# Kernel optimization log

Hardware: AMD Instinct MI355X
Metric: run time of the kernel (lower is better)

## Reference

```python
import jax
import jax.numpy as jnp
from jax import lax

D_MODEL = 2048
BATCH = 2
SEQ = 4096
DEPTH = 2

N_MIXERS = 2
ATT_HEADS = 16
ATT_HEAD_DIM = D_MODEL // ATT_HEADS
DILATED_PATTERNS = ((128, 1), (512, 4), (2048, 16))
ATT_BLOCK = 128
LSTM_HEADS = 4
LSTM_V_DIM = D_MODEL // LSTM_HEADS
LSTM_QK_DIM = LSTM_V_DIM // 2
LSTM_QK_WIDTH = LSTM_HEADS * LSTM_QK_DIM
LSTM_IN_WIDTH = 2 * LSTM_QK_WIDTH + 2 * D_MODEL + 2 * LSTM_HEADS
LSTM_CHUNK = 64
LSTM_CONV = 4
FFN_DIM = ((8 * D_MODEL // 3 + 255) // 256) * 256
FFN_CONV = 3
NORM_EPS = 1e-6


def rms_norm(x, g):
    xf = x.astype(jnp.float32)
    y = xf * lax.rsqrt(jnp.mean(xf * xf, axis=-1, keepdims=True) + NORM_EPS)
    return y * g.astype(jnp.float32)


def causal_dwconv(x, w, b):
    K = w.shape[0]
    S = x.shape[1]
    xp = jnp.pad(x, ((0, 0), (K - 1, 0), (0, 0)))
    y = b
    for j in range(K):
        y = y + w[j] * xp[:, j:j + S]
    return y


def dilated_branch(q, k, v, window, dil):
    B, H, S, hd = q.shape
    n_sub = -(-S // dil)
    nb = -(-n_sub // ATT_BLOCK)
    lp = nb * ATT_BLOCK
    pad = lp * dil - S

    def to_blocks(t):
        t = jnp.pad(t, ((0, 0), (0, 0), (0, pad), (0, 0)))
        t = t.reshape(B, H, lp, dil, hd).transpose(0, 1, 3, 2, 4)
        return t.reshape(B, H, dil, nb, ATT_BLOCK, hd)

    def with_prev(t):
        prev = jnp.pad(t[:, :, :, :-1], ((0, 0), (0, 0), (0, 0), (1, 0), (0, 0), (0, 0)))
        return jnp.concatenate([prev, t], axis=4)

    qb = to_blocks(q)
    kb = with_prev(to_blocks(k))
    vb = with_prev(to_blocks(v))
    s = jnp.einsum('bhrnid,bhrnjd->bhrnij', qb, kb)
    i = jnp.arange(ATT_BLOCK)[:, None]
    j = jnp.arange(2 * ATT_BLOCK)[None, :]
    dist = ATT_BLOCK + i - j
    band = (dist >= 0) & (dist <= window // dil)
    has_prev = (jnp.arange(nb) > 0)[:, None, None] | (j >= ATT_BLOCK)[None]
    valid = band[None] & has_prev
    s = jnp.where(valid, s, -jnp.inf)
    mx = jnp.max(s, axis=-1, keepdims=True)
    p = jnp.exp(s - mx)
    den = jnp.sum(p, axis=-1)
    o = jnp.einsum('bhrnij,bhrnjd->bhrnid', p, vb) / den[..., None]
    lse = mx[..., 0] + jnp.log(den)
    o = o.reshape(B, H, dil, lp, hd).transpose(0, 1, 3, 2, 4).reshape(B, H, lp * dil, hd)[:, :, :S]
    lse = lse.reshape(B, H, dil, lp).transpose(0, 1, 3, 2).reshape(B, H, lp * dil)[:, :, :S]
    return o, lse


def dilated_attention(x, norm_g, w_qkv, q_gain, k_gain, w_o):
    B, S, _ = x.shape
    h = rms_norm(x, norm_g).astype(x.dtype)
    z = (h @ w_qkv).reshape(B, S, 3, ATT_HEADS, ATT_HEAD_DIM)
    z = z.astype(jnp.float32).transpose(2, 0, 3, 1, 4)
    q = rms_norm(z[0], q_gain) * (ATT_HEAD_DIM ** -0.5)
    k = rms_norm(z[1], k_gain)
    v = z[2]
    outs = []
    lses = []
    for window, dil in DILATED_PATTERNS:
        o, l = dilated_branch(q, k, v, window, dil)
        outs.append(o)
        lses.append(l)
    wts = jax.nn.softmax(jnp.stack(lses), axis=0)
    o = jnp.einsum('gbhs,gbhsd->bshd', wts, jnp.stack(outs)).reshape(B, S, D_MODEL)
    return o.astype(x.dtype) @ w_o


def mlstm_mixer(x, norm_g, w_in, gate_bias, conv_w, conv_b, head_gain, w_out):
    B, S, _ = x.shape
    H, dk, dv, L = LSTM_HEADS, LSTM_QK_DIM, LSTM_V_DIM, LSTM_CHUNK
    QKW = LSTM_QK_WIDTH
    h = rms_norm(x, norm_g).astype(x.dtype)
    z = h @ w_in
    qk = jax.nn.silu(causal_dwconv(z[..., :2 * QKW], conv_w, conv_b)).astype(jnp.float32)
    q = qk[..., :QKW].reshape(B, S, H, dk).transpose(0, 2, 1, 3)
    k = qk[..., QKW:].reshape(B, S, H, dk).transpose(0, 2, 1, 3) * (dk ** -0.5)
    v = z[..., 2 * QKW:2 * QKW + D_MODEL].astype(jnp.float32).reshape(B, S, H, dv).transpose(0, 2, 1, 3)
    o_gate = jax.nn.sigmoid(z[..., 2 * QKW + D_MODEL:2 * QKW + 2 * D_MODEL].astype(jnp.float32))
    gates = (z[..., 2 * QKW + 2 * D_MODEL:].astype(jnp.float32) + gate_bias.astype(jnp.float32)).transpose(0, 2, 1)
    log_i = gates[:, :H]
    log_f = jax.nn.log_sigmoid(gates[:, H:])
    nc = S // L

    def chunks(t):
        return jnp.moveaxis(t.reshape((B, H, nc, L) + t.shape[3:]), 2, 0)

    causal = jnp.tril(jnp.ones((L, L), dtype=bool))

    def step(carry, inp):
        C, n, m = carry
        qc, kc, vc, lic, lfc = inp
        b = jnp.cumsum(lfc, axis=-1)
        D = jnp.where(causal, b[..., :, None] - b[..., None, :] + lic[..., None, :], -jnp.inf)
        g = b + m[..., None]
        m_t = jnp.maximum(g, jnp.max(D, axis=-1))
        P = jnp.exp(D - m_t[..., None])
        inter = jnp.exp(g - m_t)
        W = P * jnp.einsum('bhld,bhsd->bhls', qc, kc)
        num = inter[..., None] * jnp.einsum('bhld,bhde->bhle', qc, C) + jnp.einsum('bhls,bhse->bhle', W, vc)
        den = inter * jnp.einsum('bhld,bhd->bhl', qc, n) + jnp.sum(W, axis=-1)
        h_c = num / jnp.maximum(jnp.abs(den), jnp.exp(-m_t))[..., None]
        bL = b[..., -1]
        a = bL[..., None] - b + lic
        m_new = jnp.maximum(bL + m, jnp.max(a, axis=-1))
        decay = jnp.exp(bL + m - m_new)
        wts = jnp.exp(a - m_new[..., None])
        C_new = decay[..., None, None] * C + jnp.einsum('bhs,bhsd,bhse->bhde', wts, kc, vc)
        n_new = decay[..., None] * n + jnp.einsum('bhs,bhsd->bhd', wts, kc)
        return (C_new, n_new, m_new), h_c

    init = (jnp.zeros((B, H, dk, dv), jnp.float32), jnp.zeros((B, H, dk), jnp.float32), jnp.zeros((B, H), jnp.float32))
    _, hs = lax.scan(step, init, (chunks(q), chunks(k), chunks(v), chunks(log_i), chunks(log_f)))
    hs = jnp.moveaxis(hs, 0, 2).reshape(B, H, S, dv).transpose(0, 2, 1, 3)
    hs = rms_norm(hs, head_gain.reshape(H, dv)).reshape(B, S, D_MODEL) * o_gate
    return hs.astype(x.dtype) @ w_out


def conv_ffn(x, norm_g, w_up, conv_w, conv_b, w_down):
    h = rms_norm(x, norm_g).astype(x.dtype)
    u = causal_dwconv(h @ w_up, conv_w, conv_b)
    gate = u[..., :FFN_DIM]
    up = u[..., FFN_DIM:]
    return (jax.nn.silu(gate) * up) @ w_down


def setup_inputs(seed: int = 0) -> dict:
    key = jax.random.key(seed)
    ks = jax.random.split(key, 24)
    n_a = (DEPTH + 1) // 2
    n_b = DEPTH // 2
    res = (2 * DEPTH) ** -0.5
    f32 = jnp.float32

    def nrm(k, shape, scale):
        return scale * jax.random.normal(k, shape, f32)

    def gain(k, shape):
        return 1.0 + nrm(k, shape, 0.05)

    def conv_init(k, n, width, ch):
        ident = jnp.zeros((width, ch), f32).at[width - 1].set(1.0)
        return ident[None] + nrm(k, (n, width, ch), 0.3)

    x = jax.random.normal(ks[0], (BATCH, SEQ, D_MODEL), f32)
    lstm_gate_bias = jnp.concatenate([
        nrm(ks[8], (n_b, LSTM_HEADS), 0.1),
        jnp.linspace(3.0, 6.0, LSTM_HEADS, dtype=f32)[None] + nrm(ks[9], (n_b, LSTM_HEADS), 0.1)], axis=1)
    return {
        'x': x,
        'attn_norm': gain(ks[1], (n_a, D_MODEL)),
        'attn_w_qkv': nrm(ks[2], (n_a, D_MODEL, 3 * D_MODEL), D_MODEL ** -0.5),
        'attn_q_gain': gain(ks[3], (n_a, ATT_HEAD_DIM)),
        'attn_k_gain': gain(ks[4], (n_a, ATT_HEAD_DIM)),
        'attn_w_o': nrm(ks[5], (n_a, D_MODEL, D_MODEL), res * D_MODEL ** -0.5),
        'lstm_norm': gain(ks[6], (n_b, D_MODEL)),
        'lstm_w_in': nrm(ks[7], (n_b, D_MODEL, LSTM_IN_WIDTH), D_MODEL ** -0.5),
        'lstm_gate_bias': lstm_gate_bias,
        'lstm_conv_w': conv_init(ks[10], n_b, LSTM_CONV, 2 * LSTM_QK_WIDTH),
        'lstm_conv_b': nrm(ks[11], (n_b, 2 * LSTM_QK_WIDTH), 0.01),
        'lstm_head_gain': gain(ks[12], (n_b, D_MODEL)),
        'lstm_w_out': nrm(ks[13], (n_b, D_MODEL, D_MODEL), res * D_MODEL ** -0.5),
        'ffn_norm': gain(ks[14], (DEPTH, D_MODEL)),
        'ffn_w_up': nrm(ks[15], (DEPTH, D_MODEL, 2 * FFN_DIM), D_MODEL ** -0.5),
        'ffn_conv_w': conv_init(ks[16], DEPTH, FFN_CONV, 2 * FFN_DIM),
        'ffn_conv_b': nrm(ks[17], (DEPTH, 2 * FFN_DIM), 0.01),
        'ffn_w_down': nrm(ks[18], (DEPTH, FFN_DIM, D_MODEL), res * FFN_DIM ** -0.5),
    }


def reference(x, attn_norm, attn_w_qkv, attn_q_gain, attn_k_gain, attn_w_o,
              lstm_norm, lstm_w_in, lstm_gate_bias, lstm_conv_w, lstm_conv_b, lstm_head_gain, lstm_w_out,
              ffn_norm, ffn_w_up, ffn_conv_w, ffn_conv_b, ffn_w_down):
    for i in range(DEPTH):
        j = i // N_MIXERS
        if i % N_MIXERS == 0:
            x = x + dilated_attention(x, attn_norm[j], attn_w_qkv[j], attn_q_gain[j], attn_k_gain[j], attn_w_o[j])
        else:
            x = x + mlstm_mixer(x, lstm_norm[j], lstm_w_in[j], lstm_gate_bias[j], lstm_conv_w[j],
                                lstm_conv_b[j], lstm_head_gain[j], lstm_w_out[j])
        x = x + conv_ffn(x, ffn_norm[i], ffn_w_up[i], ffn_conv_w[i], ffn_conv_b[i], ffn_w_down[i])
    return x
```

## Files before the change

kernel.hip:

```cpp
#include <hip/hip_runtime.h>
#include <cstdio>
#include <cstdint>
#include <cstring>

namespace pg8 {
#define PG8_LAS __attribute__((address_space(3)))
typedef unsigned short bf16_t;
typedef short bf16x8 __attribute__((ext_vector_type(8)));
typedef float f32x4 __attribute__((ext_vector_type(4)));
typedef unsigned u32x4 __attribute__((ext_vector_type(4)));
constexpr int BM = 256, BK = 64, HALF = 128, HTB = HALF * BK * 2  , STAGE_BYTES = 8 * HTB, NXCD = 8, WGM = 8;

__host__ __device__ __forceinline__ int lds_byte(int r, int c) { const int st = (r >> 4) * 2 + (c >> 5), rr = r & 15, cc = c & 31, ob = rr * 64 + cc * 2; return st * 1024 + (ob ^ (((ob >> 9) & 1) << 5)); }
__host__ __device__ __forceinline__ void stage_rc(int b, int& R, int& C) { const int st = b / 1024, sb = b % 1024, swz = sb ^ (((sb >> 9) & 1) << 5); R = (st >> 1) * 16 + swz / 64; C = (st & 1) * 32 + (swz % 64) / 2; }
__host__ __device__ __forceinline__ int perm32(int rho) { const int n = rho >> 4, i = rho & 15; return 8 * (i >> 2) + 4 * n + (i & 3); }

struct Unit { int pm, pn; };
struct Gemm { const bf16_t* A; const bf16_t* Bt; int M, N, K; };

struct StaticOrder {
    int nM, nN, nwg, G, c;
    __host__ __device__ void init(int M, int N, int G_, int c_) { nM = M / BM; nN = N / BM; nwg = nM * nN; G = G_; c = c_; }
    __host__ __device__ void init_tiles(int nM_, int nN_, int G_, int c_) { nM = nM_; nN = nN_; nwg = nM * nN; G = G_; c = c_; }
    __host__ __device__ bool next(int i, Unit& u) const {
        const long L = (long)i * G + c; if (L >= nwg) return false;
        int wgid = (int)L; { const int q = nwg / NXCD, r = nwg % NXCD, xcd = wgid % NXCD, off = wgid / NXCD; wgid = (xcd < r ? xcd * (q + 1) : r * (q + 1) + (xcd - r) * q) + off; }
        const int nig = WGM * nN, gid = wgid / nig, fm = gid * WGM, gsz = (nM - fm) < WGM ? (nM - fm) : WGM;
        u.pm = fm + ((wgid % nig) % gsz); u.pn = (wgid % nig) / gsz; return true;
    }
    __device__ __forceinline__ void a_ready(const Unit&) const {}
    __device__ __forceinline__ void done(const Unit&) const {}
};
__device__ __forceinline__ unsigned cvt_pk_bf16(float lo, float hi) { unsigned r; asm volatile("v_cvt_pk_bf16_f32 %0, %1, %2" : "=v"(r) : "v"(lo), "v"(hi)); return r; }
typedef float f32x2 __attribute__((ext_vector_type(2)));
__device__ __forceinline__ f32x2 gelu_pk(f32x2 v) {
    const f32x2 av = __builtin_elementwise_abs(v), d = av * 0.2316418882f + 1.0f;
    f32x2 t; t.x = __builtin_amdgcn_rcpf(d.x); t.y = __builtin_amdgcn_rcpf(d.y);
    f32x2 q = t * 0.5307027145f + (-0.7265760135f); q = q * t + 0.7107068705f; q = q * t + (-0.142248368f); q = q * t + 0.127414796f; q = q * t;
    const f32x2 s = (v * v) * (-0.72134752044f);
    f32x2 e; e.x = __builtin_amdgcn_exp2f(s.x); e.y = __builtin_amdgcn_exp2f(s.y);
    const f32x2 m = v * (q * e), r = v - m;
    f32x2 o; o.x = v.x < 0.f ? m.x : r.x; o.y = v.y < 0.f ? m.y : r.y; return o;
}

template <int ACT  > struct EpiBf16 {
    static constexpr bool PERM = true, AFTER_DRAIN = false, ACC_INIT = false; static_assert(ACT == 0 || ACT == 1, "EpiBf16: ACT is 0 (none) or 1 (gelu_pk)");
    static __host__ __device__ __forceinline__ int a_row0(int pm) { return pm * BM; }
    static __host__ __device__ __forceinline__ int b_row0(int pn) { return pn * BM; }
    bf16_t* O; int ldc; const float* bias; int split_cols; size_t split_stride; float scale0;
    __device__ __forceinline__ void operator()(const f32x4 (&acc)[2][2][4][2], const Unit& u, int wr, int wc, int fr, int fq, int ui) const {
        const int row0 = u.pm * BM + wr * 64 + fr; int colt = u.pn * BM; bf16_t* base = O;
        float sc = 1.f; if (split_cols) { const int t = colt / split_cols; base += (size_t)t * split_stride; colt -= t * split_cols; if (t == 0) sc = scale0; }
        const int col0 = colt + wc * 32 + 8 * fq, bcol0 = u.pn * BM + wc * 32 + 8 * fq;
        f32x4 bv[2][2];
#pragma unroll
        for (int bj = 0; bj < 2; ++bj)
#pragma unroll
            for (int n = 0; n < 2; ++n) bv[bj][n] = bias ? *(const f32x4*)(bias + bcol0 + bj * HALF + 4 * n) : (f32x4){0.f, 0.f, 0.f, 0.f};
#pragma unroll
        for (int ai = 0; ai < 2; ++ai)
#pragma unroll
            for (int m = 0; m < 4; ++m) { bf16_t* rowp = base + (size_t)(row0 + ai * HALF + m * 16) * ldc + col0;
#pragma unroll
                for (int bj = 0; bj < 2; ++bj) { f32x4 v0 = acc[ai][bj][m][0] + bv[bj][0], v1 = acc[ai][bj][m][1] + bv[bj][1];
                    if (ACT == 1) { f32x2 a = gelu_pk((f32x2){v0[0], v0[1]}), b = gelu_pk((f32x2){v0[2], v0[3]}), c = gelu_pk((f32x2){v1[0], v1[1]}), d = gelu_pk((f32x2){v1[2], v1[3]});
                        v0 = (f32x4){a.x, a.y, b.x, b.y}; v1 = (f32x4){c.x, c.y, d.x, d.y}; }
                    v0 = v0 * sc; v1 = v1 * sc; u32x4 w; w.x = cvt_pk_bf16(v0[0], v0[1]); w.y = cvt_pk_bf16(v0[2], v0[3]); w.z = cvt_pk_bf16(v1[0], v1[1]); w.w = cvt_pk_bf16(v1[2], v1[3]);
                    *(u32x4*)(rowp + bj * HALF) = w; } }
    }
};
template <bool RB_IN, bool RB_OUT, bool WITH_SSQ> struct EpiRes {
    static constexpr bool PERM = true, AFTER_DRAIN = false, ACC_INIT = true;
    static __host__ __device__ __forceinline__ int a_row0(int pm) { return pm * BM; }
    static __host__ __device__ __forceinline__ int b_row0(int pn) { return pn * BM; }
    const void* base; void* out; int ldc; float* ssq;
    static __device__ __forceinline__ f32x4 up2(unsigned lo, unsigned hi) { return (f32x4){__builtin_bit_cast(float, lo << 16), __builtin_bit_cast(float, lo & 0xffff0000u), __builtin_bit_cast(float, hi << 16), __builtin_bit_cast(float, hi & 0xffff0000u)}; }
    __device__ __forceinline__ void init(f32x4 (&acc)[2][2][4][2], const Unit& u, int wr, int wc, int fr, int fq) const {
        const int row0 = u.pm * BM + wr * 64 + fr, col0 = u.pn * BM + wc * 32 + 8 * fq;
#pragma unroll
        for (int ai = 0; ai < 2; ++ai)
#pragma unroll
            for (int m = 0; m < 4; ++m) { const size_t ro = (size_t)(row0 + ai * HALF + m * 16) * ldc + col0;
#pragma unroll
                for (int bj = 0; bj < 2; ++bj) { const size_t o = ro + bj * HALF;
                    if constexpr (RB_IN) { const u32x4 w = *(const u32x4*)((const bf16_t*)base + o); acc[ai][bj][m][0] = up2(w.x, w.y); acc[ai][bj][m][1] = up2(w.z, w.w); }
                    else { acc[ai][bj][m][0] = *(const f32x4*)((const float*)base + o); acc[ai][bj][m][1] = *(const f32x4*)((const float*)base + o + 4); } } }
    }
    __device__ __forceinline__ void operator()(const f32x4 (&acc)[2][2][4][2], const Unit& u, int wr, int wc, int fr, int fq, int ui) const {
        const int row0 = u.pm * BM + wr * 64 + fr, col0 = u.pn * BM + wc * 32 + 8 * fq;
#pragma unroll
        for (int ai = 0; ai < 2; ++ai)
#pragma unroll
            for (int m = 0; m < 4; ++m) { const size_t ro = (size_t)(row0 + ai * HALF + m * 16) * ldc + col0; float q = 0.f;
#pragma unroll
                for (int bj = 0; bj < 2; ++bj) { const size_t o = ro + bj * HALF; const f32x4 v0 = acc[ai][bj][m][0], v1 = acc[ai][bj][m][1];
                    if constexpr (RB_OUT) { u32x4 w; w.x = cvt_pk_bf16(v0[0], v0[1]); w.y = cvt_pk_bf16(v0[2], v0[3]); w.z = cvt_pk_bf16(v1[0], v1[1]); w.w = cvt_pk_bf16(v1[2], v1[3]); *(u32x4*)((bf16_t*)out + o) = w; }
                    else { *(f32x4*)((float*)out + o) = v0; *(f32x4*)((float*)out + o + 4) = v1; }
                    if constexpr (WITH_SSQ) q += ((v0[0] * v0[0] + v0[1] * v0[1]) + (v0[2] * v0[2] + v0[3] * v0[3])) + ((v1[0] * v1[0] + v1[1] * v1[1]) + (v1[2] * v1[2] + v1[3] * v1[3])); }
                if constexpr (WITH_SSQ) { q += __shfl_xor(q, 16); q += __shfl_xor(q, 32); if (fq == 0) ssq[(size_t)(row0 + ai * HALF + m * 16) * 32 + 4 * u.pn + wc] = q; } }
    }
};
struct EpiQKV {
    static constexpr bool PERM = true, AFTER_DRAIN = false, ACC_INIT = false;
    static __host__ __device__ __forceinline__ int a_row0(int pm) { return pm * BM; }
    static __host__ __device__ __forceinline__ int b_row0(int pn) { return pn * BM; }
    bf16_t* O; int ldc; const float* qg; const float* kg; PG8_LAS float* part; float qscale;
    __device__ __forceinline__ void operator()(const f32x4 (&acc)[2][2][4][2], const Unit& u, int wr, int wc, int fr, int fq, int ui) const {
        const int kind = u.pn >> 3;
        const int row0 = u.pm * BM + wr * 64 + fr, col0 = u.pn * BM + wc * 32 + 8 * fq;
        if (kind < 2) {
#pragma unroll
            for (int ai = 0; ai < 2; ++ai)
#pragma unroll
                for (int m = 0; m < 4; ++m)
#pragma unroll
                    for (int bj = 0; bj < 2; ++bj) { const f32x4 a = acc[ai][bj][m][0], b = acc[ai][bj][m][1];
                        float q = ((a[0] * a[0] + a[1] * a[1]) + (a[2] * a[2] + a[3] * a[3])) + ((b[0] * b[0] + b[1] * b[1]) + (b[2] * b[2] + b[3] * b[3]));
                        q += __shfl_xor(q, 16); q += __shfl_xor(q, 32);
                        if (fq == 0) part[((ai * HALF + wr * 64 + m * 16 + fr) * 2 + bj) * 4 + wc] = q; }
        }
        asm volatile("s_waitcnt lgkmcnt(0)" ::: "memory"); __builtin_amdgcn_s_barrier(); asm volatile("" ::: "memory");
        f32x4 g0 = (f32x4){1.f, 1.f, 1.f, 1.f}, g1 = g0;
        if (kind < 2) { const float* gp = (kind == 0 ? qg : kg) + wc * 32 + 8 * fq; g0 = *(const f32x4*)gp; g1 = *(const f32x4*)(gp + 4); }
        const float sc = (kind == 0) ? qscale : 1.f;
#pragma unroll
        for (int ai = 0; ai < 2; ++ai)
#pragma unroll
            for (int m = 0; m < 4; ++m) { bf16_t* rowp = O + (size_t)(row0 + ai * HALF + m * 16) * ldc + col0;
#pragma unroll
                for (int bj = 0; bj < 2; ++bj) { float rs = 1.f;
                    if (kind < 2) { const f32x4 pp = *(const PG8_LAS f32x4*)(part + ((ai * HALF + wr * 64 + m * 16 + fr) * 2 + bj) * 4); rs = sc * __builtin_amdgcn_rsqf(((pp[0] + pp[1]) + (pp[2] + pp[3])) * (1.f / 128.f) + 1e-6f); }
                    const f32x4 v0 = acc[ai][bj][m][0] * g0 * rs, v1 = acc[ai][bj][m][1] * g1 * rs;
                    u32x4 w; w.x = cvt_pk_bf16(v0[0], v0[1]); w.y = cvt_pk_bf16(v0[2], v0[3]); w.z = cvt_pk_bf16(v1[0], v1[1]); w.w = cvt_pk_bf16(v1[2], v1[3]);
                    *(u32x4*)(rowp + bj * HALF) = w; } }
    }
};
__device__ __forceinline__ float dpp_ror1(float v) { return __builtin_bit_cast(float, __builtin_amdgcn_mov_dpp(__builtin_bit_cast(int, v), 0x121, 0xf, 0xf, true)); }
__device__ __forceinline__ float dpp_ror2(float v) { return __builtin_bit_cast(float, __builtin_amdgcn_mov_dpp(__builtin_bit_cast(int, v), 0x122, 0xf, 0xf, true)); }
struct EpiConvGate {
    static constexpr bool PERM = true, AFTER_DRAIN = false, ACC_INIT = false;
    static constexpr int TPS = 17, TSTRIDE = 241, SEQL = 4096, FF = 5632;
    static __host__ __device__ __forceinline__ int a_row0(int pm) { return (pm / TPS) * SEQL + (pm % TPS) * TSTRIDE - 2; }
    static __host__ __device__ __forceinline__ int b_row0(int pn) { return pn * BM; }
    bf16_t* G; const float* cw; const float* cb; PG8_LAS float* tails; const float* ssq;
    __device__ __forceinline__ void operator()(const f32x4 (&acc)[2][2][4][2], const Unit& u, int wr, int wc, int fr, int fq, int ui) const {
        const int wid = wr * 4 + wc, seq = u.pm / TPS, tbase = (u.pm % TPS) * TSTRIDE - 2;
        const int ch0 = 128 * u.pn + 32 * wc + 8 * fq;
        if (fr >= 14) {
#pragma unroll
            for (int ai = 0; ai < 2; ++ai)
#pragma unroll
                for (int bj = 0; bj < 2; ++bj)
#pragma unroll
                    for (int n = 0; n < 2; ++n) *(PG8_LAS f32x4*)(tails + (((wid * 2 + ai) * 2 + (fr - 14)) * 2 + bj) * 32 + fq * 8 + n * 4) = acc[ai][bj][3][n];
        }
        const PG8_LAS float* rsl = tails + 2048 + 256 * ui;
        PG8_LAS float* coef = tails + 2048 + 12 * 256;
        { const int tid_ = threadIdx.x; if (tid_ < 256) { const int a_ = tid_ >> 5, c_ = tid_ & 31;
            const float* src = (a_ < 6 ? cw + (a_ >> 1) * 2 * FF : cb) + (a_ & 1) * FF + 128 * u.pn + 4 * c_;
            *(PG8_LAS f32x4*)(coef + a_ * 128 + 4 * c_) = *(const f32x4*)src; } }
        asm volatile("s_waitcnt lgkmcnt(0)" ::: "memory"); __builtin_amdgcn_s_barrier(); asm volatile("" ::: "memory");
        const bool is15 = (fr == 15), ge14 = (fr >= 14);
#pragma unroll
        for (int ai = 0; ai < 2; ++ai) {
            const bool has_src = !(ai == 0 && wr == 0);
            const int swid = (wr ^ 1) * 4 + wc, sai = (wr == 1) ? ai : ai - 1;
#pragma unroll
            for (int n = 0; n < 2; ++n) {
                f32x4 gv[4];
#pragma unroll
                for (int bj = 0; bj < 2; ++bj) {
                    const PG8_LAS float* cfp = coef + bj * 128 + 32 * wc + 8 * fq + 4 * n;
                    const f32x4 w0 = *(const PG8_LAS f32x4*)cfp, w1 = *(const PG8_LAS f32x4*)(cfp + 256), w2 = *(const PG8_LAS f32x4*)(cfp + 512), bb = *(const PG8_LAS f32x4*)(cfp + 768);
                    f32x4 prev = (f32x4){0.f, 0.f, 0.f, 0.f};
                    if (ge14 && has_src) { prev = *(const PG8_LAS f32x4*)(tails + (((swid * 2 + sai) * 2 + (fr - 14)) * 2 + bj) * 32 + fq * 8 + n * 4);
                        if (ssq) prev = prev * rsl[128 * ai + 64 * wr - 16 + fr]; }
#pragma unroll
                    for (int m = 0; m < 4; ++m) {
                        f32x4 cur = acc[ai][bj][m][n]; if (ssq) cur = cur * rsl[128 * ai + 64 * wr + 16 * m + fr];
                        const int t = tbase + 128 * ai + 64 * wr + 16 * m + fr;
                        f32x4 cv;
#pragma unroll
                        for (int e = 0; e < 4; ++e) {
                            float p1 = dpp_ror1(is15 ? prev[e] : cur[e]), p2 = dpp_ror2(ge14 ? prev[e] : cur[e]);
                            if (ai == 0 && m == 0) { p1 = (t >= 1) ? p1 : 0.f; p2 = (t >= 2) ? p2 : 0.f; }
                            cv[e] = bb[e] + w0[e] * p2 + w1[e] * p1 + w2[e] * cur[e]; }
                        if (bj == 0) {
#pragma unroll
                            for (int e = 0; e < 4; ++e) gv[m][e] = cv[e] * __builtin_amdgcn_rcpf(1.f + __expf(-cv[e]));
                        } else { const f32x4 o = gv[m] * cv; const int rl = 128 * ai + 64 * wr + 16 * m + fr;
                            if (rl >= 2 && rl < 2 + TSTRIDE && t < SEQL) { typedef unsigned u32x2 __attribute__((ext_vector_type(2))); u32x2 w; w.x = cvt_pk_bf16(o[0], o[1]); w.y = cvt_pk_bf16(o[2], o[3]);
                                *(u32x2*)(G + (size_t)(seq * SEQL + t) * FF + ch0 + 4 * n) = w; } }
                        prev = cur;
                    }
                }
            }
        }
    }
};
struct EpiConvGateT {
    static constexpr bool PERM = true, AFTER_DRAIN = false, ACC_INIT = false;
    static constexpr int TPS = 17, TSTRIDE = 241, SEQL = 4096, FF = 5632;
    static __host__ __device__ __forceinline__ int a_row0(int pm) { return pm * BM; }
    static __host__ __device__ __forceinline__ int b_row0(int pn) { return (pn / TPS) * SEQL + (pn % TPS) * TSTRIDE - 2; }
    bf16_t* G; const float* cw; const float* cb; PG8_LAS float* xl;
    __device__ __forceinline__ void operator()(f32x4 (&acc)[2][2][4][2], const Unit& u, int wr, int wc, int fr, int fq, int ui) const {
        const int wid = wr * 4 + wc, lane = fq * 16 + fr, seq = u.pn / TPS, tbase = (u.pn % TPS) * TSTRIDE - 2;
        PG8_LAS unsigned* tails = (PG8_LAS unsigned*)xl; PG8_LAS unsigned short* ob = (PG8_LAS unsigned short*)(xl + 2048) + wid * 512; PG8_LAS float* coef = xl + 4096; const PG8_LAS float* rsl = xl + 5120 + 256 * ui;
#pragma unroll
        for (int bj = 0; bj < 2; ++bj) { const f32x4 r0 = *(const PG8_LAS f32x4*)(rsl + 128 * bj + 32 * wc + 8 * fq), r1 = *(const PG8_LAS f32x4*)(rsl + 128 * bj + 32 * wc + 8 * fq + 4);
#pragma unroll
            for (int ai = 0; ai < 2; ++ai)
#pragma unroll
                for (int m = 0; m < 4; ++m) { acc[ai][bj][m][0] = acc[ai][bj][m][0] * r0; acc[ai][bj][m][1] = acc[ai][bj][m][1] * r1; } }
        if (fq == 3) {
#pragma unroll
            for (int bj = 0; bj < 2; ++bj)
#pragma unroll
                for (int ai = 0; ai < 2; ++ai)
#pragma unroll
                    for (int m = 0; m < 4; ++m) tails[((wid * 2 + bj) * 8 + ai * 4 + m) * 16 + fr] = cvt_pk_bf16(acc[ai][bj][m][1][2], acc[ai][bj][m][1][3]);
        }
        { const int tid_ = threadIdx.x; if (tid_ < 256) { const int a_ = tid_ >> 5, c_ = tid_ & 31, up_ = a_ >> 2, j_ = a_ & 3;
            const float* src = (j_ < 3 ? cw + j_ * 2 * FF : cb) + up_ * FF + 128 * u.pm + 4 * c_;
            *(PG8_LAS f32x4*)(coef + a_ * 128 + 4 * c_) = *(const f32x4*)src; } }
        asm volatile("s_waitcnt lgkmcnt(0)" ::: "memory"); __builtin_amdgcn_s_barrier(); asm volatile("" ::: "memory");
#pragma unroll
        for (int bj = 0; bj < 2; ++bj) {
            const bool has_src = (wc > 0) || (bj == 1);
            const int swid = (wc > 0) ? wid - 1 : wr * 4 + 3, sbj = (wc > 0) ? bj : 0;
            const bool firstgrp = (tbase < 0) && (bj == 0) && (wc == 0) && (fq == 0);
#pragma unroll
            for (int mp = 0; mp < 2; ++mp) {
                unsigned pk[2][2][2];
#pragma unroll
                for (int mq = 0; mq < 2; ++mq) { const int m = 2 * mp + mq;
                    float cv[2][8];
#pragma unroll
                    for (int ai = 0; ai < 2; ++ai) {
                        float sq[8];
#pragma unroll
                        for (int j = 0; j < 8; ++j) sq[j] = acc[ai][bj][m][j >> 2][j & 3];
                        float p6 = __shfl_up(sq[6], 16), p7 = __shfl_up(sq[7], 16);
                        if (fq == 0) { unsigned tv = 0u; if (has_src) tv = tails[((swid * 2 + sbj) * 8 + ai * 4 + m) * 16 + fr];
                            p6 = __builtin_bit_cast(float, tv << 16); p7 = __builtin_bit_cast(float, tv & 0xffff0000u); }
                        if (firstgrp) { sq[0] = 0.f; sq[1] = 0.f; }
                        const PG8_LAS float* cf = coef + ai * 512 + 64 * wr + 16 * m + fr; const float w0 = cf[0], w1 = cf[128], w2 = cf[256], bb = cf[384];
                        cv[ai][0] = bb + w0 * p6 + w1 * p7 + w2 * sq[0];
                        cv[ai][1] = bb + w0 * p7 + w1 * sq[0] + w2 * sq[1];
#pragma unroll
                        for (int j = 2; j < 8; ++j) cv[ai][j] = bb + w0 * sq[j - 2] + w1 * sq[j - 1] + w2 * sq[j];
                    }
                    float o[8];
#pragma unroll
                    for (int j = 0; j < 8; ++j) o[j] = cv[0][j] * __builtin_amdgcn_rcpf(1.f + __expf(-cv[0][j])) * cv[1][j];
#pragma unroll
                    for (int n = 0; n < 2; ++n) { pk[mq][n][0] = cvt_pk_bf16(o[4 * n], o[4 * n + 1]); pk[mq][n][1] = cvt_pk_bf16(o[4 * n + 2], o[4 * n + 3]); }
                }
#pragma unroll
                for (int n = 0; n < 2; ++n) {
#pragma unroll
                    for (int mq = 0; mq < 2; ++mq) {
                        ob[(4 * fq + 0) * 32 + 16 * mq + fr] = (unsigned short)(pk[mq][n][0] & 0xffffu); ob[(4 * fq + 1) * 32 + 16 * mq + fr] = (unsigned short)(pk[mq][n][0] >> 16);
                        ob[(4 * fq + 2) * 32 + 16 * mq + fr] = (unsigned short)(pk[mq][n][1] & 0xffffu); ob[(4 * fq + 3) * 32 + 16 * mq + fr] = (unsigned short)(pk[mq][n][1] >> 16); }
                    asm volatile("s_waitcnt lgkmcnt(0)" ::: "memory");
                    { const int trow = lane >> 2, chunk = lane & 3; const u32x4 v = *(const PG8_LAS u32x4*)(ob + trow * 32 + chunk * 8);
                      const int tl = 128 * bj + 32 * wc + 8 * (trow >> 2) + 4 * n + (trow & 3), t = tbase + tl;
                      asm volatile("s_waitcnt lgkmcnt(0)" ::: "memory");
                      if (tl >= 2 && tl < 2 + TSTRIDE && t < SEQL) *(u32x4*)(G + (size_t)(seq * SEQL + t) * FF + 128 * u.pm + 64 * wr + 32 * mp + 8 * chunk) = v; }
                }
            }
        }
    }
};
template <class Epi, class Sched, bool ALIGN_EPI = false, bool SP2 = false>
__device__ __forceinline__ void gemm_phase(PG8_LAS unsigned char* lds, const Gemm g, const Sched& S, const Epi& E) {
    const int tid = threadIdx.x, wid = __builtin_amdgcn_readfirstlane(tid >> 6), lane = tid & 63, wr = wid >> 2, wc = wid & 3, fr = lane & 15, fq = lane >> 4;
    const int K = g.K, nt = K / BK;
    unsigned voffA[2], voffB[2];
#pragma unroll
    for (int i = 0; i < 2; ++i) { int R, C; stage_rc(tid * 16 + i * 8192, R, C); const int Rb = Epi::PERM ? ((R & ~31) + perm32(R & 31)) : R;
        voffA[i] = (unsigned)(R * K + C) * 2u; voffB[i] = (unsigned)(Rb * K + C) * 2u; }
    const size_t kstep = (size_t)(BK * 2);
    const size_t hstep = (size_t)HALF * K * 2;
    const size_t tstep = 2 * hstep;
    const unsigned ldsw = (unsigned)wid * 1024u;
    const int aoff = lds_byte(wr * 64 + fr, fq * 8), boff = lds_byte(wc * 32 + fr, fq * 8);
#define PG8_SA(b, h) (((b) * 2 + (h)) * HTB)
#define PG8_SB(b, h) ((4 + (b) * 2 + (h)) * HTB)
#define PG8_STAGE(bufoff, gbase, voff) do { _Pragma("unroll") for (int _i = 0; _i < 2; ++_i) \
        __builtin_amdgcn_global_load_lds((const unsigned*)((const char*)(gbase) + (voff)[_i]), (PG8_LAS unsigned*)(lds + (bufoff) + ldsw + _i * 8192), 16, 0, 0); } while (0)
#define PG8_LDA(dst, b, h) do { _Pragma("unroll") for (int m = 0; m < 4; ++m) _Pragma("unroll") for (int k = 0; k < 2; ++k) dst[m][k] = *(const PG8_LAS bf16x8*)(lds + PG8_SA(b, h) + aoff + m * 2048 + k * 1024); } while (0)
#define PG8_LDB(dst, b, h) do { _Pragma("unroll") for (int n = 0; n < 2; ++n) _Pragma("unroll") for (int k = 0; k < 2; ++k) dst[n][k] = *(const PG8_LAS bf16x8*)(lds + PG8_SB(b, h) + boff + n * 2048 + k * 1024); } while (0)
#define PG8_MMA(ai, bj, At, Bt) do { __builtin_amdgcn_s_setprio(1); _Pragma("unroll") for (int m = 0; m < 4; ++m) _Pragma("unroll") for (int n = 0; n < 2; ++n) _Pragma("unroll") for (int k = 0; k < 2; ++k) \
        acc[ai][bj][m][n] = __builtin_amdgcn_mfma_f32_16x16x32_bf16(Bt[n][k], At[m][k], acc[ai][bj][m][n], 0, 0, 0); __builtin_amdgcn_s_setprio(0); } while (0)
#define PG8_WAIT_V(n) asm volatile("s_waitcnt vmcnt(" #n ")" ::: "memory")
#define PG8_WAIT_L(n) asm volatile("s_waitcnt lgkmcnt(" #n ")" ::: "memory")
#define PG8_BAR __builtin_amdgcn_s_barrier()
#define PG8_SCHED __builtin_amdgcn_sched_barrier(0)
    Unit cur, nxt; int ui = 0;
    if (!S.next(0, cur)) return;
    f32x4 acc[2][2][4][2];
    if constexpr (Epi::ACC_INIT) E.init(acc, cur, wr, wc, fr, fq); else {
#pragma unroll
    for (int a = 0; a < 2; ++a)
#pragma unroll
        for (int b = 0; b < 2; ++b)
#pragma unroll
            for (int m = 0; m < 4; ++m)
#pragma unroll
                for (int n = 0; n < 2; ++n) acc[a][b][m][n] = (f32x4){0.f, 0.f, 0.f, 0.f}; }
    bf16x8 At[4][2], B0[2][2], B1[2][2];
    const char* cA = (const char*)g.A + (long)Epi::a_row0(cur.pm) * (long)(K * 2); const char* cB = (const char*)g.Bt + (long)Epi::b_row0(cur.pn) * (long)(K * 2);
    S.a_ready(cur);
    if constexpr (SP2) {
        PG8_STAGE(PG8_SB(0, 0), cB, voffB); PG8_STAGE(PG8_SB(0, 1), cB + hstep, voffB); PG8_STAGE(PG8_SA(0, 0), cA, voffA); PG8_STAGE(PG8_SA(0, 1), cA + hstep, voffA);
        if (wr == 1) PG8_BAR;
        PG8_WAIT_V(2); PG8_BAR;
        PG8_STAGE(PG8_SB(1, 0), cB + kstep, voffB); PG8_STAGE(PG8_SA(1, 0), cA + kstep, voffA); PG8_STAGE(PG8_SB(1, 1), cB + hstep + kstep, voffB);
        PG8_WAIT_V(6); PG8_BAR;
    } else {
        PG8_STAGE(PG8_SB(0, 0), cB, voffB); PG8_STAGE(PG8_SA(0, 0), cA, voffA); PG8_STAGE(PG8_SB(0, 1), cB + hstep, voffB); PG8_STAGE(PG8_SA(0, 1), cA + hstep, voffA);
        if (wr == 1) PG8_BAR;
        PG8_WAIT_V(4); PG8_BAR;
        PG8_STAGE(PG8_SB(1, 0), cB + kstep, voffB); PG8_STAGE(PG8_SA(1, 0), cA + kstep, voffA); PG8_STAGE(PG8_SB(1, 1), cB + hstep + kstep, voffB);
        PG8_WAIT_V(6); PG8_BAR;
    }
    for (;;) {
        const bool has_next = S.next(ui + 1, nxt);
        const char* nA = has_next ? (const char*)g.A + (long)Epi::a_row0(nxt.pm) * (long)(K * 2) : cA; const char* nB = has_next ? (const char*)g.Bt + (long)Epi::b_row0(nxt.pn) * (long)(K * 2) : cB;
        for (int t = 0; t < nt; t += 2) {
            const bool last = (t == nt - 2);
            const char* a1 = cA + (size_t)(t + 1) * kstep;
            const char* a2 = last ? nA : cA + (size_t)(t + 2) * kstep; const char* b2 = last ? nB : cB + (size_t)(t + 2) * kstep;
            const char* a3 = a2 + kstep; const char* b3 = b2 + kstep;
            if (last && has_next) S.a_ready(nxt);
            if constexpr (SP2) {
            PG8_LDB(B0, 0, 0); PG8_LDB(B1, 0, 1); PG8_SCHED; PG8_LDA(At, 0, 0); PG8_STAGE(PG8_SA(1, 1), a1 + hstep, voffA);
            PG8_WAIT_V(8); PG8_WAIT_L(0); PG8_BAR; PG8_MMA(0, 0, At, B0); PG8_MMA(0, 1, At, B1); PG8_BAR; PG8_SCHED;
            PG8_LDA(At, 0, 1); PG8_STAGE(PG8_SB(0, 0), b2, voffB); PG8_STAGE(PG8_SB(0, 1), b2 + hstep, voffB); PG8_STAGE(PG8_SA(0, 0), a2, voffA);
            PG8_WAIT_V(8); PG8_WAIT_L(0); PG8_BAR; PG8_MMA(1, 0, At, B0); PG8_MMA(1, 1, At, B1); PG8_BAR; PG8_SCHED;
            PG8_LDB(B0, 1, 0); PG8_LDB(B1, 1, 1); PG8_SCHED; PG8_LDA(At, 1, 0); PG8_STAGE(PG8_SA(0, 1), a2 + hstep, voffA);
            PG8_WAIT_V(8); PG8_WAIT_L(0); PG8_BAR; PG8_MMA(0, 0, At, B0); PG8_MMA(0, 1, At, B1); PG8_BAR; PG8_SCHED;
            PG8_LDA(At, 1, 1); PG8_STAGE(PG8_SB(1, 0), b3, voffB); PG8_STAGE(PG8_SB(1, 1), b3 + hstep, voffB); PG8_STAGE(PG8_SA(1, 0), a3, voffA);
            PG8_WAIT_V(8); PG8_WAIT_L(0); PG8_BAR; PG8_MMA(1, 0, At, B0); PG8_MMA(1, 1, At, B1); PG8_BAR; PG8_SCHED;
            } else {
            PG8_LDB(B0, 0, 0); PG8_SCHED; PG8_LDA(At, 0, 0); PG8_STAGE(PG8_SA(1, 1), a1 + hstep, voffA);
            PG8_WAIT_L(8); PG8_BAR; PG8_WAIT_L(0); PG8_MMA(0, 0, At, B0); PG8_BAR; PG8_SCHED;
            PG8_LDB(B1, 0, 1); PG8_STAGE(PG8_SB(0, 0), b2, voffB);
            PG8_BAR; PG8_WAIT_L(0); PG8_MMA(0, 1, At, B1); PG8_BAR;
            PG8_LDA(At, 0, 1); PG8_STAGE(PG8_SA(0, 0), a2, voffA);
            PG8_BAR; PG8_WAIT_L(0); PG8_MMA(1, 0, At, B0); PG8_BAR; PG8_SCHED;
            PG8_STAGE(PG8_SB(0, 1), b2 + hstep, voffB);
            PG8_WAIT_V(6); PG8_BAR; PG8_MMA(1, 1, At, B1); PG8_BAR;
            PG8_LDB(B0, 1, 0); PG8_SCHED; PG8_LDA(At, 1, 0); PG8_STAGE(PG8_SA(0, 1), a2 + hstep, voffA);
            PG8_WAIT_L(8); PG8_BAR; PG8_WAIT_L(0); PG8_MMA(0, 0, At, B0); PG8_BAR; PG8_SCHED;
            PG8_LDB(B1, 1, 1); PG8_STAGE(PG8_SB(1, 0), b3, voffB);
            PG8_BAR; PG8_WAIT_L(0); PG8_MMA(0, 1, At, B1); PG8_BAR;
            PG8_LDA(At, 1, 1); PG8_STAGE(PG8_SA(1, 0), a3, voffA);
            PG8_BAR; PG8_WAIT_L(0); PG8_MMA(1, 0, At, B0); PG8_BAR; PG8_SCHED;
            PG8_STAGE(PG8_SB(1, 1), b3 + hstep, voffB);
            PG8_WAIT_V(6); PG8_BAR; PG8_MMA(1, 1, At, B1); PG8_BAR;
            }
        }
        if constexpr (ALIGN_EPI) { if (wr == 0) PG8_BAR; }
        if constexpr (!Epi::AFTER_DRAIN) { E(acc, cur, wr, wc, fr, fq, ui); S.done(cur); }
        if (!has_next) break;
        if constexpr (Epi::ACC_INIT) E.init(acc, nxt, wr, wc, fr, fq); else {
#pragma unroll
        for (int a = 0; a < 2; ++a)
#pragma unroll
            for (int b = 0; b < 2; ++b)
#pragma unroll
                for (int m = 0; m < 4; ++m)
#pragma unroll
                    for (int n = 0; n < 2; ++n) acc[a][b][m][n] = (f32x4){0.f, 0.f, 0.f, 0.f}; }
        cur = nxt; cA = nA; cB = nB; ++ui;
        if constexpr (ALIGN_EPI) { if (wr == 1) PG8_BAR; }
    }
    PG8_WAIT_V(0);
    if constexpr (!ALIGN_EPI) { if (wr == 0) PG8_BAR; }
    PG8_BAR;
    if constexpr (Epi::AFTER_DRAIN) { E.fused(acc, cur, wr, wc, fr, fq, lds, wid, lane); S.done(cur); }
#undef PG8_SA
#undef PG8_SB
#undef PG8_STAGE
#undef PG8_LDA
#undef PG8_LDB
#undef PG8_MMA
#undef PG8_WAIT_V
#undef PG8_WAIT_L
#undef PG8_BAR
#undef PG8_SCHED
}
}

constexpr int BATCH = 2, SEQ = 4096, DM = 2048, MROWS = BATCH * SEQ;
constexpr int AH = 16, AHD = 128, NQKV = 3 * DM;
constexpr int LH = 4, LDV = 512, LDK = 256, QKW = 1024, INW = 6152, INW_MAIN = 6144;
constexpr int FFN = 5632, FFN2 = 2 * FFN;
constexpr float NORM_EPS = 1e-6f;

typedef unsigned short bf16;
typedef unsigned v4u __attribute__((ext_vector_type(4)));
typedef unsigned v2u __attribute__((ext_vector_type(2)));
typedef float f32x4 __attribute__((ext_vector_type(4)));
typedef float f32x2 __attribute__((ext_vector_type(2)));
#define LAS __attribute__((address_space(3)))

__device__ __forceinline__ unsigned f2bf(float f) { unsigned u = __builtin_bit_cast(unsigned, f); return (u + 0x7fffu + ((u >> 16) & 1u)) >> 16; }
__device__ __forceinline__ unsigned pk2(float lo, float hi) { unsigned r; asm("v_cvt_pk_bf16_f32 %0, %1, %2" : "=v"(r) : "v"(lo), "v"(hi)); return r; }
template <int N> __device__ __forceinline__ float dpp_ror(float v) { return __builtin_bit_cast(float, __builtin_amdgcn_mov_dpp(__builtin_bit_cast(int, v), 0x120 + N, 0xf, 0xf, true)); }
__device__ __forceinline__ float row16_sum(float v) { v += dpp_ror<1>(v); v += dpp_ror<2>(v); v += dpp_ror<4>(v); v += dpp_ror<8>(v); return v; }
__device__ __forceinline__ float bf2f(unsigned short b) { return __builtin_bit_cast(float, (unsigned)b << 16); }
__device__ __forceinline__ float bflo(unsigned w) { return __builtin_bit_cast(float, w << 16); }
__device__ __forceinline__ float bfhi(unsigned w) { return __builtin_bit_cast(float, w & 0xffff0000u); }
__device__ __forceinline__ float wave_sum(float v) {
#pragma unroll
    for (int o = 1; o < 64; o <<= 1) v += __shfl_xor(v, o);
    return v;
}
__device__ __forceinline__ float sigmoidf_(float x) { return __builtin_amdgcn_rcpf(1.f + __expf(-x)); }
__device__ __forceinline__ float siluf_(float x) { return x * __builtin_amdgcn_rcpf(1.f + __expf(-x)); }

constexpr size_t MiB = 1u << 20;
constexpr size_t WS_CTL = 0;
constexpr size_t WS_WQKV = 1 * MiB;
constexpr size_t WS_WO   = WS_WQKV + (size_t)NQKV * DM * 2;
constexpr size_t WS_WIN  = WS_WO + (size_t)DM * DM * 2;
constexpr size_t WS_WOUT = WS_WIN + (size_t)INW_MAIN * DM * 2;
constexpr size_t WS_WUP  = WS_WOUT + (size_t)DM * DM * 2;
constexpr size_t WS_WDN  = WS_WUP + 2 * (size_t)FFN2 * DM * 2;
constexpr size_t WS_HN   = WS_WDN + 2 * (size_t)DM * FFN * 2;
constexpr size_t WS_G    = WS_HN + (size_t)MROWS * DM * 2;
constexpr size_t WS_R    = WS_G + (size_t)MROWS * FFN * 2;
constexpr size_t WS_QKV  = WS_R;
constexpr size_t WS_O    = WS_QKV + (size_t)MROWS * NQKV * 2;
constexpr size_t WS_QKC  = WS_O + (size_t)MROWS * DM * 2;
constexpr size_t WS_HS   = WS_QKC + (size_t)MROWS * DM * 2;
constexpr size_t WS_U    = WS_R;
constexpr size_t WS_REND = WS_HS + (size_t)MROWS * DM * 4;
static_assert(WS_U + (size_t)MROWS * FFN2 * 2 <= WS_REND, "U overlay");
constexpr size_t WS_GATES = WS_REND;
constexpr size_t WS_SU   = WS_GATES + (size_t)MROWS * 8 * 4;
constexpr size_t WS_SM   = WS_SU + 8 * SEQ * 4;
constexpr size_t WS_SE   = WS_SM + 8 * SEQ * 4;
constexpr size_t WS_NST  = WS_SE + 8 * SEQ * 4;
constexpr size_t WS_CST  = WS_NST + 8 * 64 * 256 * 4;
constexpr size_t WS_SSQ  = WS_CST + (size_t)8 * 64 * 17 * 16384;
constexpr size_t WS_GWT  = WS_SSQ + (size_t)MROWS * 32 * 4;
constexpr size_t WS_XR   = WS_HS;
constexpr size_t WS_END  = WS_GWT + (size_t)DM * 8 * 4;
static_assert(WS_END <= 738000000, "workspace");

__device__ __forceinline__ void transpose_load(const float* W, int ldn, int nblk, int item, int lane, f32x4 (&v)[8]) {
    const int kb = item / nblk, nb = item % nblk, k0 = 64 * kb, n0 = 32 * nb;
#pragma unroll
    for (int i = 0; i < 8; ++i) v[i] = *(const f32x4*)(W + (size_t)(k0 + 8 * i + (lane >> 3)) * ldn + n0 + 4 * (lane & 7));
}
__device__ __forceinline__ void transpose_store(const f32x4 (&v)[8], int K, int nblk, bf16* WT, LAS float* scr, int item, int lane, bool gate_perm, const LAS float* kgain) {
    const int kb = item / nblk, nb = item % nblk, k0 = 64 * kb, n0 = 32 * nb;
    const int r0 = !gate_perm ? n0 : (n0 < FFN ? (n0 / 128) * 256 + (n0 % 128) : ((n0 - FFN) / 128) * 256 + 128 + ((n0 - FFN) % 128));
#pragma unroll
    for (int i = 0; i < 8; ++i) { LAS float* d = scr + (8 * i + (lane >> 3)) * 33 + 4 * (lane & 7); d[0] = v[i][0]; d[1] = v[i][1]; d[2] = v[i][2]; d[3] = v[i][3]; }
    asm volatile("s_waitcnt lgkmcnt(0)" ::: "memory");
    const int c = lane & 7;
    f32x4 ga = (f32x4){1.f, 1.f, 1.f, 1.f}, gb = ga;
    if (kgain) { ga = *(const LAS f32x4*)(kgain + k0 + 8 * c); gb = *(const LAS f32x4*)(kgain + k0 + 8 * c + 4); }
#pragma unroll
    for (int j = 0; j < 4; ++j) { const int n = (lane >> 3) + 8 * j; const LAS float* s = scr + (8 * c) * 33 + n;
        v4u o; o.x = pk2(s[0 * 33] * ga[0], s[1 * 33] * ga[1]); o.y = pk2(s[2 * 33] * ga[2], s[3 * 33] * ga[3]); o.z = pk2(s[4 * 33] * gb[0], s[5 * 33] * gb[1]); o.w = pk2(s[6 * 33] * gb[2], s[7 * 33] * gb[3]);
        *(v4u*)(WT + (size_t)(r0 + n) * K + k0 + 8 * c) = o; }
    asm volatile("s_waitcnt lgkmcnt(0)" ::: "memory");
}

#define XB_TMO      128
#define XB_XCNT(j)  (256  + 64 * (j))
#define XB_XSUB(j)  (1280 + 64 * (j))
#define XB_XGEN(j)  (2304 + 64 * (j))
#define XB_TOP      3328
#define XB_TOPGEN   3392
#define XCD_BAR_WORDS 3456
#define XB_SPIN_CAP (1u << 18)

__device__ __forceinline__ unsigned xb_ld(unsigned* p)              { return __hip_atomic_load(p, __ATOMIC_RELAXED, __HIP_MEMORY_SCOPE_AGENT); }
__device__ __forceinline__ unsigned xb_add(unsigned* p, unsigned v) { return __hip_atomic_fetch_add(p, v, __ATOMIC_RELAXED, __HIP_MEMORY_SCOPE_AGENT); }
__device__ __forceinline__ unsigned xb_xcc_id() { return (unsigned)__builtin_amdgcn_s_getreg((3 << 11) | 20) & 0xFu; }
#define XB_SPIN(cond, bar) do { unsigned _sp = 0; while (cond) { __builtin_amdgcn_s_sleep(1); \
    if ((++_sp & 255u) == 0u) { if (xb_ld(&(bar)[XB_TMO])) break; if (_sp > XB_SPIN_CAP) { atomicAdd(&(bar)[XB_TMO], 1u); break; } } } } while (0)

struct XcdBarrier {
    unsigned* bar; unsigned x;
    volatile LAS unsigned* st;
};

__device__ __forceinline__ XcdBarrier xcd_barrier_post(unsigned* bar, volatile LAS unsigned* st) {
    XcdBarrier b; b.bar = bar; b.x = xb_xcc_id(); b.st = st;
    if (threadIdx.x == 0) (void)xb_add(&bar[XB_XCNT(b.x)], 1u);
    return b;
}
__device__ __forceinline__ void xcd_barrier_complete(unsigned* bar, unsigned x, unsigned& nloc, unsigned& nx) {
    const unsigned G = gridDim.x * gridDim.y * gridDim.z;
    unsigned sum, cnt, mine, sp = 0u;
    for (;;) {
        sum = 0u; cnt = 0u; mine = 0u;
#pragma unroll
        for (unsigned j = 0; j < 16; ++j) { const unsigned c = xb_ld(&bar[XB_XCNT(j)]); sum += c; cnt += (c > 0u) ? 1u : 0u; mine = (j == x) ? c : mine; }
        if (sum == G) break;
        __builtin_amdgcn_s_sleep(1);
        if ((++sp & 255u) == 0u) { if (xb_ld(&bar[XB_TMO])) break; if (sp > XB_SPIN_CAP) { atomicAdd(&bar[XB_TMO], 1u); break; } }
    }
    nloc = mine > 0u ? mine : 1u; nx = cnt > 0u ? cnt : 1u;
}

__device__ __forceinline__ void xcd_barrier(const XcdBarrier& b) {
    asm volatile("s_waitcnt vmcnt(0)" ::: "memory");
    __syncthreads();
    if (threadIdx.x == 0) {
        unsigned* bar = b.bar;
        __builtin_amdgcn_s_waitcnt(0);
        unsigned nloc = b.st[0], nx = b.st[1];
        if (nloc == 0u) { xcd_barrier_complete(bar, b.x, nloc, nx); b.st[0] = nloc; b.st[1] = nx; }
        const unsigned old = xb_add(&bar[XB_XSUB(b.x)], 1u);
        const unsigned gen = old / nloc;
        if (old + 1u == (gen + 1u) * nloc) {
            __builtin_amdgcn_fence(__ATOMIC_RELEASE, "agent");
            asm volatile("s_waitcnt vmcnt(0)" ::: "memory");
            const unsigned og = xb_add(&bar[XB_TOP], 1u);
            const unsigned tg = og / nx;
            if (og + 1u == (tg + 1u) * nx) xb_add(&bar[XB_TOPGEN], 1u);
            else XB_SPIN(xb_ld(&bar[XB_TOPGEN]) == tg, bar);
            __builtin_amdgcn_fence(__ATOMIC_ACQUIRE, "agent");
            xb_add(&bar[XB_XGEN(b.x)], 1u);
            asm volatile("s_waitcnt vmcnt(0)" ::: "memory");
        } else {
            XB_SPIN(xb_ld(&bar[XB_XGEN(b.x)]) == gen, bar);
            __builtin_amdgcn_fence(__ATOMIC_ACQUIRE, "agent");
            asm volatile("s_waitcnt vmcnt(0)" ::: "memory");
        }
    }
    __syncthreads();
}


constexpr int NWAVES = 8, NTHREADS = 512;
constexpr int RING_BYTES = 131072;
constexpr int MISC_OFF = 163840 - 256;
constexpr int LDS_BYTES = 163840;
constexpr int CW_BAR = 4096;
constexpr size_t CTL_ZERO_BYTES = 64 * 1024;

struct Args { const float* in[18]; float* out; unsigned char* ws; int ph_lo, ph_hi; };

struct Frame {
    LAS unsigned char* lds; int tid, lane, wave, vcu, G;
};

__device__ __forceinline__ void p_convert(const Frame& F, const float* W, bf16* WT, int K, int ldn, int N, bool gate_perm = false, int rank = 0, int nranks = 0, const float* kgain = nullptr) {
    LAS float* scr = (LAS float*)(F.lds + F.wave * 16384);
    if (nranks == 0) { nranks = F.G; rank = F.vcu; }
    if (rank < 0 || rank >= nranks) return;
    const int gw = rank * NWAVES + F.wave, NGW = nranks * NWAVES;
    const int nblk = N / 32, items = (K / 64) * nblk;
    const LAS float* kgl = nullptr;
    if (kgain) { LAS float* gl = (LAS float*)(F.lds + NWAVES * 16384); __syncthreads();
        for (int i = F.tid; i < K / 4; i += NTHREADS) *(LAS f32x4*)(gl + 4 * i) = *(const f32x4*)(kgain + 4 * i);
        __syncthreads(); kgl = gl; }
    f32x4 cur[8], nxt[8];
    if (gw < items) transpose_load(W, ldn, nblk, gw, F.lane, nxt);
    for (int it = gw; it < items; it += NGW) {
#pragma unroll
        for (int i = 0; i < 8; ++i) cur[i] = nxt[i];
        if (it + NGW < items) transpose_load(W, ldn, nblk, it + NGW, F.lane, nxt);
        transpose_store(cur, K, nblk, WT, scr, it, F.lane, gate_perm, kgl);
    }
}

__device__ __forceinline__ void p_pack_gates(const Frame& F, const float* w_in, float* gwt) {
    for (int id = F.vcu * NTHREADS + F.tid; id < DM * 2; id += F.G * NTHREADS) { const int k = id >> 1, hf = id & 1; *(f32x4*)(gwt + k * 8 + hf * 4) = *(const f32x4*)(w_in + (size_t)k * INW + INW_MAIN + hf * 4); }
}
template <bool XBF> __device__ __forceinline__ int nrm_idx(int q, int lane) { return XBF ? 2 * (64 * (q >> 1) + lane) + (q & 1) : 64 * q + lane; }
template <bool XBF> __device__ __forceinline__ f32x4 nrm_ld(const void* x, size_t row, int q, int lane) {
    if constexpr (XBF) { const v2u w = ((const v2u*)((const bf16*)x + row * DM))[nrm_idx<XBF>(q, lane)]; return (f32x4){bflo(w.x), bfhi(w.x), bflo(w.y), bfhi(w.y)}; }
    else return ((const f32x4*)((const float*)x + row * DM))[nrm_idx<XBF>(q, lane)];
}
template <bool XBF> __device__ __forceinline__ void p_rmsnorm(const Frame& F, const void* x, const float* g, bf16* hn, const float* w_in, const float* gate_bias, float* gates) {
    const int gw = F.vcu * NWAVES + F.wave, NGW = F.G * NWAVES, lane = F.lane;
    LAS float* gwl = (LAS float*)F.lds;
    if (w_in) { __syncthreads();
#pragma unroll
        for (int i = 0; i < 8; ++i) { const int id = F.tid + NTHREADS * i, k = id >> 1; *(LAS f32x4*)(gwl + (k >> 3) * 68 + (k & 7) * 8 + (id & 1) * 4) = *(const f32x4*)(w_in + id * 4); }
        __syncthreads(); }
    f32x4 gg[8], nx[8];
#pragma unroll
    for (int j = 0; j < 8; ++j) gg[j] = ((const f32x4*)g)[nrm_idx<XBF>(j, lane)];
    if (gw < MROWS) {
#pragma unroll
        for (int j = 0; j < 8; ++j) nx[j] = nrm_ld<XBF>(x, (size_t)gw, j, lane); }
    for (int row = gw; row < MROWS; row += NGW) {
        f32x4 v[8]; float s = 0.f;
#pragma unroll
        for (int j = 0; j < 8; ++j) { v[j] = nx[j]; s += (v[j].x * v[j].x + v[j].y * v[j].y) + (v[j].z * v[j].z + v[j].w * v[j].w); }
        if (row + NGW < MROWS) {
#pragma unroll
            for (int j = 0; j < 8; ++j) nx[j] = nrm_ld<XBF>(x, (size_t)(row + NGW), j, lane); }
        const float rstd = 1.f / sqrtf(wave_sum(s) * (1.f / DM) + NORM_EPS);
#pragma unroll
        for (int j = 0; j < 8; ++j) v[j] = v[j] * rstd * gg[j];
        if constexpr (XBF) { v4u* o16 = (v4u*)(hn + (size_t)row * DM) + lane;
#pragma unroll
            for (int jj = 0; jj < 4; ++jj) { v4u w; w.x = pk2(v[2 * jj].x, v[2 * jj].y); w.y = pk2(v[2 * jj].z, v[2 * jj].w); w.z = pk2(v[2 * jj + 1].x, v[2 * jj + 1].y); w.w = pk2(v[2 * jj + 1].z, v[2 * jj + 1].w); o16[64 * jj] = w; } }
        else {
            const bool odd = lane & 1; bf16* ob_ = hn + (size_t)row * DM;
#pragma unroll
            for (int jj = 0; jj < 4; ++jj) { const unsigned a0 = pk2(v[2 * jj].x, v[2 * jj].y), a1 = pk2(v[2 * jj].z, v[2 * jj].w), b0 = pk2(v[2 * jj + 1].x, v[2 * jj + 1].y), b1 = pk2(v[2 * jj + 1].z, v[2 * jj + 1].w);
                const unsigned s0 = odd ? a0 : b0, s1 = odd ? a1 : b1;
                const unsigned r0 = (unsigned)__builtin_amdgcn_mov_dpp((int)s0, 0xB1, 0xf, 0xf, true), r1 = (unsigned)__builtin_amdgcn_mov_dpp((int)s1, 0xB1, 0xf, 0xf, true);
                v4u w; if (odd) { w.x = r0; w.y = r1; w.z = b0; w.w = b1; } else { w.x = a0; w.y = a1; w.z = r0; w.w = r1; }
                *(v4u*)(ob_ + 4 * (64 * (2 * jj + (odd ? 1 : 0)) + (lane & ~1))) = w; } }
        if (w_in) {
            float acc[8];
#pragma unroll
            for (int q = 0; q < 8; ++q) acc[q] = 0.f;
#pragma unroll
            for (int j = 0; j < 8; ++j) { asm volatile("" ::: "memory");
#pragma unroll
                for (int e = 0; e < 4; ++e) { const int k = 4 * nrm_idx<XBF>(j, lane) + e; const LAS float* wp = gwl + (k >> 3) * 68 + (k & 7) * 8; const f32x4 a = *(const LAS f32x4*)wp, b = *(const LAS f32x4*)(wp + 4); const float hv = v[j][e];
                    acc[0] += hv * a.x; acc[1] += hv * a.y; acc[2] += hv * a.z; acc[3] += hv * a.w; acc[4] += hv * b.x; acc[5] += hv * b.y; acc[6] += hv * b.z; acc[7] += hv * b.w; } }
#pragma unroll
            for (int q = 0; q < 8; ++q) acc[q] = wave_sum(acc[q]);
            if (lane < 8) { float r = acc[0];
#pragma unroll
                for (int q = 1; q < 8; ++q) r = (lane == q) ? acc[q] : r;
                gates[(size_t)row * 8 + lane] = r + gate_bias[lane]; }
        }
    }
}

__device__ __forceinline__ void unpack8(const v4u v, float (&f)[8]) { f[0] = bflo(v.x); f[1] = bfhi(v.x); f[2] = bflo(v.y); f[3] = bfhi(v.y); f[4] = bflo(v.z); f[5] = bfhi(v.z); f[6] = bflo(v.w); f[7] = bfhi(v.w); }
__device__ __forceinline__ void p_lstm_conv(const Frame& F, const bf16* z, const float* cw, const float* cb, bf16* qk) {
    constexpr int NCH = DM / 8, SEGR = 16, NSEG = MROWS / SEGR;
    const int total = NCH * NSEG, stride = F.G * NTHREADS;
    for (int item = F.vcu * NTHREADS + F.tid; item < total; item += stride) {
        const int cc = item % NCH, seg = item / NCH, c = 8 * cc, r0 = seg * SEGR, t0 = r0 & (SEQ - 1);
        float w[4][8], bb[8];
        { const f32x4 b0 = *(const f32x4*)(cb + c), b1 = *(const f32x4*)(cb + c + 4);
#pragma unroll
          for (int e = 0; e < 4; ++e) { bb[e] = b0[e]; bb[4 + e] = b1[e]; }
#pragma unroll
          for (int j = 0; j < 4; ++j) { const f32x4 w0 = *(const f32x4*)(cw + j * DM + c), w1 = *(const f32x4*)(cw + j * DM + c + 4);
#pragma unroll
              for (int e = 0; e < 4; ++e) { w[j][e] = w0[e]; w[j][4 + e] = w1[e]; } } }
        const float sc = (c >= QKW) ? 0.0625f : 1.f;
        float x3[8], x2[8], x1[8];
#pragma unroll
        for (int e = 0; e < 8; ++e) { x3[e] = 0.f; x2[e] = 0.f; x1[e] = 0.f; }
        if (t0 > 0) { unpack8(*(const v4u*)(z + (size_t)(r0 - 3) * INW_MAIN + c), x3); unpack8(*(const v4u*)(z + (size_t)(r0 - 2) * INW_MAIN + c), x2); unpack8(*(const v4u*)(z + (size_t)(r0 - 1) * INW_MAIN + c), x1); }
#pragma unroll 4
        for (int r = 0; r < SEGR; ++r) {
            float x0[8]; unpack8(*(const v4u*)(z + (size_t)(r0 + r) * INW_MAIN + c), x0);
            float o[8];
#pragma unroll
            for (int e = 0; e < 8; ++e) { const float a = bb[e] + w[0][e] * x3[e] + w[1][e] * x2[e] + w[2][e] * x1[e] + w[3][e] * x0[e]; o[e] = siluf_(a) * sc; x3[e] = x2[e]; x2[e] = x1[e]; x1[e] = x0[e]; }
            v4u ow; ow.x = pk2(o[0], o[1]); ow.y = pk2(o[2], o[3]); ow.z = pk2(o[4], o[5]); ow.w = pk2(o[6], o[7]);
            *(v4u*)(qk + (size_t)(r0 + r) * DM + c) = ow;
        }
    }
}

typedef short bf16x8 __attribute__((ext_vector_type(8)));
typedef short s16x4 __attribute__((ext_vector_type(4)));
typedef float f32x16 __attribute__((ext_vector_type(16)));
typedef __attribute__((address_space(3))) const unsigned char* lds_cptr;
__device__ __forceinline__ s16x4 vtr(lds_cptr p) { return __builtin_bit_cast(s16x4, __builtin_amdgcn_ds_read_tr16_b64_v4i16((__attribute__((address_space(3))) s16x4*)p)); }
__device__ __forceinline__ bf16x8 cat8(s16x4 lo, s16x4 hi) { return (bf16x8){lo[0], lo[1], lo[2], lo[3], hi[0], hi[1], hi[2], hi[3]}; }

constexpr int NSL = 17;
constexpr size_t CST_SLICE = 16384;
constexpr int L2_KSTR = 576, L2_KBUF = 64 * L2_KSTR;
constexpr int L2_VBUF = 64 * 64;

__device__ __forceinline__ float log_sigmoidf_(float x) { return (x >= 0.f) ? -log1pf(__expf(-x)) : x - log1pf(__expf(x)); }
__device__ __forceinline__ void p_lstm_scan2(const Frame& F, const float* gates, float* U, float* Mx, float* E) {
    if (F.vcu >= 8) return;
    const int bh = F.vcu, b = bh >> 2, h = bh & 3, tid = F.tid, lane = F.lane, w = F.wave, t0 = tid * 8;
    LAS float* wsum = (LAS float*)F.lds; LAS float* wmax = wsum + 8;
    const float* gb = gates + (size_t)(b * SEQ + t0) * 8;
    float lf[8], li[8];
#pragma unroll
    for (int i = 0; i < 8; ++i) { lf[i] = gb[i * 8 + 4 + h]; li[i] = gb[i * 8 + h]; }
    float s = 0.f;
#pragma unroll
    for (int i = 0; i < 8; ++i) { lf[i] = log_sigmoidf_(lf[i]); s += lf[i]; }
    float inc = s;
#pragma unroll
    for (int o = 1; o < 64; o <<= 1) { const float y = __shfl_up(inc, o); if (lane >= o) inc += y; }
    __syncthreads();
    if (lane == 63) wsum[w] = inc;
    __syncthreads();
    float base = 0.f;
#pragma unroll
    for (int q = 0; q < 8; ++q) base += (q < w) ? wsum[q] : 0.f;
    float Fc = base + inc - s, lm = -INFINITY; float u[8], Fv[8];
#pragma unroll
    for (int i = 0; i < 8; ++i) { Fc += lf[i]; Fv[i] = Fc; u[i] = li[i] - Fc; lm = fmaxf(lm, u[i]); }
    float pm = lm;
#pragma unroll
    for (int o = 1; o < 64; o <<= 1) { const float y = __shfl_up(pm, o); if (lane >= o) pm = fmaxf(pm, y); }
    if (lane == 63) wmax[w] = pm;
    __syncthreads();
    float mm = __shfl_up(pm, 1); if (lane == 0) mm = 0.f;
#pragma unroll
    for (int q = 0; q < 8; ++q) mm = fmaxf(mm, (q < w) ? wmax[q] : 0.f);
    mm = fmaxf(mm, 0.f);
#pragma unroll
    for (int i = 0; i < 8; ++i) { mm = fmaxf(mm, u[i]); U[bh * SEQ + t0 + i] = u[i]; Mx[bh * SEQ + t0 + i] = mm; E[bh * SEQ + t0 + i] = __expf(-(Fv[i] + mm)); }
    __syncthreads();
}

constexpr int S2_KSTR = 320, S2_KBUF = 64 * S2_KSTR;
constexpr int S2_VSTR = 192, S2_VBUF = 64 * S2_VSTR;
constexpr int S2_NWG = 128;
__device__ __forceinline__ void p_lstm_state(const Frame& F, const bf16* qk, const bf16* z, const float* U, const float* Mx, unsigned char* cst, float* nst) {
    const int item = F.vcu; if (item >= S2_NWG) return;
    const int bh = item >> 4, dkh = (item >> 3) & 1, dvp = item & 7, b = bh >> 2, h = bh & 3;
    const int tid = F.tid, lane = F.lane, w = F.wave, hi = lane >> 5, g1 = (lane >> 4) & 1, q4 = (lane & 15) >> 2, p4 = lane & 3, kbk = w & 3, vbk = w >> 2;
    LAS unsigned char* kb0 = F.lds; LAS unsigned char* vb0 = F.lds + 2 * S2_KBUF;
    const size_t rbase = (size_t)b * SEQ;
    const bf16* kg = qk + rbase * DM + QKW + h * LDK + 128 * dkh;
    const bf16* vg = z + rbase * INW_MAIN + 2 * QKW + h * LDV + 64 * dvp;
    const float* Ub = U + bh * SEQ; const float* Mb = Mx + bh * SEQ;
    const bool donorm = (dvp == 0);
    f32x16 acc;
#pragma unroll
    for (int r = 0; r < 16; ++r) acc[r] = 0.f;
    v4u kreg[4][2]; v4u vreg[4];
    LAS float* wtl = (LAS float*)(F.lds + 2 * S2_KBUF + 2 * S2_VBUF); LAS float* decl = wtl + SEQ; LAS float* nl = decl + 64;
    __syncthreads();
#pragma unroll
    for (int i = 0; i < 8; ++i) { const int t = tid + 512 * i; wtl[t] = __expf(Ub[t] - Mb[(t & ~63) + 63]); }
    if (tid < 64) decl[tid] = __expf((tid > 0 ? Mb[tid * 64 - 1] : 0.f) - Mb[tid * 64 + 63]);
    const int krow = tid >> 4, kch = tid & 15, vrow = tid >> 3, vch = tid & 7, nd = tid & 127, ntq = tid >> 7;
    float nacc = 0.f;
#define L2_LOAD(c, sl) do { const int t0_ = (c) * 64; \
        _Pragma("unroll") for (int i_ = 0; i_ < 2; ++i_) kreg[sl][i_] = *(const v4u*)(kg + (size_t)(t0_ + krow + 32 * i_) * DM + kch * 8); \
        vreg[sl] = *(const v4u*)(vg + (size_t)(t0_ + vrow) * INW_MAIN + vch * 8); } while (0)
#define L2_STORE(sl, buf, c_) do { \
        _Pragma("unroll") for (int i_ = 0; i_ < 2; ++i_) *(LAS v4u*)(kb0 + (buf) * S2_KBUF + (krow + 32 * i_) * S2_KSTR + kch * 16) = kreg[sl][i_]; \
        { const float wt_ = wtl[(c_) * 64 + vrow]; v4u o_; const v4u vr_ = vreg[sl]; \
            o_.x = pk2(bflo(vr_.x) * wt_, bfhi(vr_.x) * wt_); o_.y = pk2(bflo(vr_.y) * wt_, bfhi(vr_.y) * wt_); o_.z = pk2(bflo(vr_.z) * wt_, bfhi(vr_.z) * wt_); o_.w = pk2(bflo(vr_.w) * wt_, bfhi(vr_.w) * wt_); \
            *(LAS v4u*)(vb0 + (buf) * S2_VBUF + vrow * S2_VSTR + vch * 16) = o_; } } while (0)
    const int koff = (8 * hi + q4) * S2_KSTR + (32 * kbk + 16 * g1 + 4 * p4) * 2;
    const int voff = (8 * hi + q4) * S2_VSTR + (32 * vbk + 16 * g1 + 4 * p4) * 2;
    unsigned char* cdst = cst + ((size_t)(bh * 64) * NSL + (2 * dvp + vbk)) * CST_SLICE + ((size_t)((4 * dkh + kbk) * 2) * 64 + lane) * 16;
    float* ndst = nst + (size_t)(bh * 64) * LDK + 128 * dkh + nd;
    __syncthreads();
    L2_LOAD(0, 0); L2_LOAD(1, 1); L2_LOAD(2, 2); L2_LOAD(3, 3);
    L2_STORE(0, 0, 0);
    __syncthreads();
#define L2_CSTORE(c_) do { unsigned char* d = cdst + (size_t)(c_) * NSL * CST_SLICE; \
          _Pragma("unroll") for (int s_ = 0; s_ < 2; ++s_) { v4u o; o.x = pk2(acc[8 * s_ + 0], acc[8 * s_ + 1]); o.y = pk2(acc[8 * s_ + 2], acc[8 * s_ + 3]); o.z = pk2(acc[8 * s_ + 4], acc[8 * s_ + 5]); o.w = pk2(acc[8 * s_ + 6], acc[8 * s_ + 7]); \
              *(v4u*)(d + s_ * 1024) = o; } } while (0)
#define L2_ITER(c, sl, sln) do { \
        const float decay = decl[c]; \
        if (donorm) { nl[(((c) & 1) * 4 + ntq) * 128 + nd] = nacc; \
            if ((c) > 0 && tid < 128) { const LAS float* np_ = nl + ((((c) - 1) & 1) * 4) * 128 + tid; ndst[(size_t)((c) - 1) * LDK] = (np_[0] + np_[128]) + (np_[256] + np_[384]); } \
            float np = 0.f; const LAS unsigned char* kr_ = kb0 + ((c) & 1) * S2_KBUF + (16 * ntq) * S2_KSTR + nd * 2; const LAS float* wr_ = wtl + (c) * 64 + 16 * ntq; \
            _Pragma("unroll") for (int t_ = 0; t_ < 16; ++t_) np += wr_[t_] * bf2f(*(const LAS unsigned short*)(kr_ + t_ * S2_KSTR)); \
            nacc = nacc * decay + np; } \
        _Pragma("unroll") for (int r = 0; r < 16; ++r) acc[r] *= decay; \
        { lds_cptr kp = (lds_cptr)(kb0 + ((c) & 1) * S2_KBUF + koff); lds_cptr vp = (lds_cptr)(vb0 + ((c) & 1) * S2_VBUF + voff); \
          _Pragma("unroll") for (int ks = 0; ks < 4; ++ks) { \
              const bf16x8 a = cat8(vtr(kp + ks * 16 * S2_KSTR), vtr(kp + ks * 16 * S2_KSTR + 4 * S2_KSTR)); \
              const bf16x8 bb = cat8(vtr(vp + ks * 16 * S2_VSTR), vtr(vp + ks * 16 * S2_VSTR + 4 * S2_VSTR)); \
              acc = __builtin_amdgcn_mfma_f32_32x32x16_bf16(a, bb, acc, 0, 0, 0); } } \
        if ((c) + 1 < 64) { L2_STORE(sln, ((c) + 1) & 1, (c) + 1); } \
        if ((c) + 4 < 64) L2_LOAD((c) + 4, sl); \
        if ((c) + 1 < 64) L2_CSTORE((c) + 1);            \
        asm volatile("s_waitcnt lgkmcnt(0)" ::: "memory"); __builtin_amdgcn_s_barrier(); asm volatile("" ::: "memory"); } while (0)
    L2_CSTORE(0);
    for (int c4 = 0; c4 < 64; c4 += 4) { L2_ITER(c4, 0, 1); L2_ITER(c4 + 1, 1, 2); L2_ITER(c4 + 2, 2, 3); L2_ITER(c4 + 3, 3, 0); }
    if (donorm && tid < 128) { const LAS float* np_ = nl + 4 * 128 + tid; ndst[(size_t)63 * LDK] = (np_[0] + np_[128]) + (np_[256] + np_[384]); }
#undef L2_ITER
#undef L2_CSTORE
#undef L2_LOAD
#undef L2_STORE
}

constexpr int L3_QSTR = 528, L3_VSTR = 1088, L3_WSTR = 144;
constexpr int L3_Q = 0, L3_K = L3_Q + 64 * L3_QSTR, L3_V = L3_K + 64 * L3_QSTR, L3_W = L3_V + 64 * L3_VSTR, L3_SC = L3_W + 64 * L3_WSTR, L3_END = L3_SC + 8192;
__device__ __forceinline__ void p_lstm_out(const Frame& F, const bf16* qk, const bf16* z, const float* U, const float* Mx, const float* E, const unsigned char* cst, const float* nst, const float* hgain, bf16* O) {
    const int tid = F.tid, lane = F.lane, w = F.wave, hi = lane >> 5, g1 = (lane >> 4) & 1, q4 = (lane & 15) >> 2, p4 = lane & 3, l31 = lane & 31;
    LAS unsigned char* lds = F.lds;
    LAS float* sc = (LAS float*)(lds + L3_SC);
    LAS float* uS = sc, *Mrow = sc + 64, *inter = sc + 128, *Erow = sc + 192, *dinv = sc + 256, *nvec = sc + 320, *ssq = sc + 576, *rstdv = sc + 1088;
    for (int item = F.vcu; item < 8 * 64; item += F.G) {
        const int bh = item >> 6, c = item & 63, b = bh >> 2, h = bh & 3, t0 = c * 64;
        const size_t row0 = (size_t)b * SEQ + t0;
        __syncthreads();
        { v4u rq[4], rk[4], rv[8];
#pragma unroll
          for (int i = 0; i < 4; ++i) { const int id = tid + 512 * i, r = id >> 5, ch = id & 31;
              rq[i] = *(const v4u*)(qk + (row0 + r) * DM + h * LDK + ch * 8); rk[i] = *(const v4u*)(qk + (row0 + r) * DM + QKW + h * LDK + ch * 8); }
#pragma unroll
          for (int i = 0; i < 8; ++i) { const int id = tid + 512 * i, r = id >> 6, ch = id & 63; rv[i] = *(const v4u*)(z + (row0 + r) * INW_MAIN + 2 * QKW + h * LDV + ch * 8); }
#pragma unroll
          for (int i = 0; i < 4; ++i) { const int id = tid + 512 * i, r = id >> 5, ch = id & 31;
              *(LAS v4u*)(lds + L3_Q + r * L3_QSTR + ch * 16) = rq[i]; *(LAS v4u*)(lds + L3_K + r * L3_QSTR + ch * 16) = rk[i]; }
#pragma unroll
          for (int i = 0; i < 8; ++i) { const int id = tid + 512 * i, r = id >> 6, ch = id & 63; *(LAS v4u*)(lds + L3_V + r * L3_VSTR + ch * 16) = rv[i]; } }
        if (tid < 64) { const float mr = Mx[bh * SEQ + t0 + tid]; const float mp = (c > 0) ? Mx[bh * SEQ + t0 - 1] : 0.f;
            uS[tid] = U[bh * SEQ + t0 + tid]; Mrow[tid] = mr; inter[tid] = __expf(mp - mr); Erow[tid] = E[bh * SEQ + t0 + tid]; }
        else if (tid < 128) { const int i4 = tid - 64; *(LAS f32x4*)(nvec + 4 * i4) = *(const f32x4*)(nst + (size_t)(bh * 64 + c) * LDK + 4 * i4); }
        __syncthreads();
        { const int rt = w >> 1, i15 = lane & 15, quad = lane >> 4;
#pragma unroll
          for (int cc = 0; cc < 2; ++cc) { const int ct = 2 * (w & 1) + cc;
              pg8::f32x4 sacc = (pg8::f32x4){0.f, 0.f, 0.f, 0.f};
              if (ct <= rt) {
                  const LAS unsigned char* qa = lds + L3_Q + (16 * rt + i15) * L3_QSTR + quad * 16; const LAS unsigned char* ka = lds + L3_K + (16 * ct + i15) * L3_QSTR + quad * 16;
#pragma unroll
                  for (int ks = 0; ks < 8; ++ks) { const bf16x8 a = *(const LAS bf16x8*)(qa + ks * 64), bb = *(const LAS bf16x8*)(ka + ks * 64);
                      sacc = __builtin_amdgcn_mfma_f32_16x16x32_bf16(a, bb, sacc, 0, 0, 0); } }
              const int s_ = 16 * ct + i15; const float us = uS[s_];
#pragma unroll
              for (int e = 0; e < 4; ++e) { const int l_ = 16 * rt + 4 * quad + e; const float wv = (s_ <= l_) ? sacc[e] * __expf(us - Mrow[l_]) : 0.f;
                  *(LAS unsigned short*)(lds + L3_W + l_ * L3_WSTR + s_ * 2) = (unsigned short)f2bf(wv); } } }
        __syncthreads();
        { const int r = tid >> 3, part = tid & 7; const v4u wv = *(const LAS v4u*)(lds + L3_W + r * L3_WSTR + part * 16);
          float rs = (bflo(wv.x) + bfhi(wv.x)) + (bflo(wv.y) + bfhi(wv.y)) + (bflo(wv.z) + bfhi(wv.z)) + (bflo(wv.w) + bfhi(wv.w)); float qn = 0.f;
#pragma unroll
          for (int i = 0; i < 4; ++i) { const v4u qv = *(const LAS v4u*)(lds + L3_Q + r * L3_QSTR + part * 64 + i * 16); const LAS float* np = nvec + part * 32 + i * 8;
              qn += bflo(qv.x) * np[0] + bfhi(qv.x) * np[1] + bflo(qv.y) * np[2] + bfhi(qv.y) * np[3] + bflo(qv.z) * np[4] + bfhi(qv.z) * np[5] + bflo(qv.w) * np[6] + bfhi(qv.w) * np[7]; }
          float den = inter[r] * qn + rs; den += __shfl_xor(den, 1); den += __shfl_xor(den, 2); den += __shfl_xor(den, 4);
          if (part == 0) dinv[r] = 1.f / fmaxf(fabsf(den), Erow[r]); }
        f32x16 acc[2][2];
#pragma unroll
        for (int a = 0; a < 2; ++a)
#pragma unroll
            for (int bq = 0; bq < 2; ++bq)
#pragma unroll
                for (int r = 0; r < 16; ++r) acc[a][bq][r] = 0.f;
        { const unsigned char* cb = cst + ((size_t)(bh * 64 + c) * NSL + 2 * w) * CST_SLICE + (size_t)lane * 16;
          const LAS unsigned char* qa = lds + L3_Q + l31 * L3_QSTR + hi * 8;
          bf16x8 bfr[2][8];
#pragma unroll
          for (int q = 0; q < 4; ++q) { bfr[0][2 * q] = *(const bf16x8*)(cb + q * 1024); bfr[0][2 * q + 1] = *(const bf16x8*)(cb + CST_SLICE + q * 1024); }
#pragma unroll
          for (int gq = 0; gq < 4; ++gq) {
              if (gq < 3) {
#pragma unroll
                  for (int q = 0; q < 4; ++q) { bfr[(gq + 1) & 1][2 * q] = *(const bf16x8*)(cb + (4 * (gq + 1) + q) * 1024); bfr[(gq + 1) & 1][2 * q + 1] = *(const bf16x8*)(cb + CST_SLICE + (4 * (gq + 1) + q) * 1024); } }
#pragma unroll
              for (int q = 0; q < 4; ++q) { const int kk = 4 * gq + q; const bf16x8 b0 = bfr[gq & 1][2 * q], b1 = bfr[gq & 1][2 * q + 1];
                  bf16x8 a[2];
#pragma unroll
                  for (int rt = 0; rt < 2; ++rt) { const s16x4 lo = *(const LAS s16x4*)(qa + rt * 32 * L3_QSTR + kk * 32), hh = *(const LAS s16x4*)(qa + rt * 32 * L3_QSTR + kk * 32 + 16); a[rt] = cat8(lo, hh); }
                  acc[0][0] = __builtin_amdgcn_mfma_f32_32x32x16_bf16(a[0], b0, acc[0][0], 0, 0, 0);
                  acc[0][1] = __builtin_amdgcn_mfma_f32_32x32x16_bf16(a[0], b1, acc[0][1], 0, 0, 0);
                  acc[1][0] = __builtin_amdgcn_mfma_f32_32x32x16_bf16(a[1], b0, acc[1][0], 0, 0, 0);
                  acc[1][1] = __builtin_amdgcn_mfma_f32_32x32x16_bf16(a[1], b1, acc[1][1], 0, 0, 0); }
              __builtin_amdgcn_sched_barrier(0); } }
#pragma unroll
        for (int rt = 0; rt < 2; ++rt)
#pragma unroll
            for (int r = 0; r < 16; ++r) { const float f = inter[32 * rt + (r & 3) + 8 * (r >> 2) + 4 * hi]; acc[rt][0][r] *= f; acc[rt][1][r] *= f; }
        { const LAS unsigned char* wa = lds + L3_W + l31 * L3_WSTR + hi * 16;
          lds_cptr vp = (lds_cptr)(lds + L3_V + (8 * hi + q4) * L3_VSTR + (64 * w + 16 * g1 + 4 * p4) * 2);
#pragma unroll
          for (int ks = 0; ks < 4; ++ks) {
              const bf16x8 a0 = *(const LAS bf16x8*)(wa + ks * 32), a1 = *(const LAS bf16x8*)(wa + 32 * L3_WSTR + ks * 32);
              const bf16x8 b0 = cat8(vtr(vp + ks * 16 * L3_VSTR), vtr(vp + ks * 16 * L3_VSTR + 4 * L3_VSTR));
              const bf16x8 b1 = cat8(vtr(vp + ks * 16 * L3_VSTR + 64), vtr(vp + ks * 16 * L3_VSTR + 4 * L3_VSTR + 64));
              acc[0][0] = __builtin_amdgcn_mfma_f32_32x32x16_bf16(a0, b0, acc[0][0], 0, 0, 0);
              acc[0][1] = __builtin_amdgcn_mfma_f32_32x32x16_bf16(a0, b1, acc[0][1], 0, 0, 0);
              acc[1][0] = __builtin_amdgcn_mfma_f32_32x32x16_bf16(a1, b0, acc[1][0], 0, 0, 0);
              acc[1][1] = __builtin_amdgcn_mfma_f32_32x32x16_bf16(a1, b1, acc[1][1], 0, 0, 0); } }
        __syncthreads();
        { LAS unsigned short* hb = (LAS unsigned short*)(lds + L3_V);
#pragma unroll
          for (int rt = 0; rt < 2; ++rt)
#pragma unroll
              for (int r = 0; r < 16; ++r) { const int l_ = 32 * rt + (r & 3) + 8 * (r >> 2) + 4 * hi; const float dn = dinv[l_];
                  const float x0 = acc[rt][0][r] * dn, x1 = acc[rt][1][r] * dn;
                  const unsigned pw = pk2(x0, x1);
                  hb[l_ * (L3_VSTR / 2) + 64 * w + l31] = (unsigned short)(pw & 0xffffu); hb[l_ * (L3_VSTR / 2) + 64 * w + 32 + l31] = (unsigned short)(pw >> 16);
                  float q2 = x0 * x0 + x1 * x1; q2 += __shfl_xor(q2, 1); q2 += __shfl_xor(q2, 2); q2 += __shfl_xor(q2, 4); q2 += __shfl_xor(q2, 8); q2 += __shfl_xor(q2, 16);
                  if (l31 == 0) ssq[w * 64 + l_] = q2; } }
        __syncthreads();
        if (tid < 64) { float tot = 0.f;
#pragma unroll
            for (int ww = 0; ww < 8; ++ww) tot += ssq[ww * 64 + tid];
            rstdv[tid] = 1.f / sqrtf(tot * (1.f / LDV) + NORM_EPS); }
        __syncthreads();
        { const int ch = tid & 63; const f32x4 ga = *(const f32x4*)(hgain + h * LDV + ch * 8), gb = *(const f32x4*)(hgain + h * LDV + ch * 8 + 4);
#pragma unroll 2
          for (int i = 0; i < 8; ++i) { const int r = (tid >> 6) + 8 * i;
              const v4u ogv = *(const v4u*)(z + (row0 + r) * INW_MAIN + 2 * QKW + DM + h * LDV + ch * 8);
              const v4u hv = *(const LAS v4u*)(lds + L3_V + r * L3_VSTR + ch * 16);
              float hf[8], gf[8]; unpack8(hv, hf); unpack8(ogv, gf);
              const float rstd = rstdv[r];
#pragma unroll
              for (int e = 0; e < 8; ++e) gf[e] = rstd * __builtin_amdgcn_rcpf(1.f + __expf(-gf[e]));
              v4u o; o.x = pk2(hf[0] * ga[0] * gf[0], hf[1] * ga[1] * gf[1]); o.y = pk2(hf[2] * ga[2] * gf[2], hf[3] * ga[3] * gf[3]);
              o.z = pk2(hf[4] * gb[0] * gf[4], hf[5] * gb[1] * gf[5]); o.w = pk2(hf[6] * gb[2] * gf[6], hf[7] * gb[3] * gf[7]);
              *(v4u*)(O + (row0 + r) * DM + h * LDV + ch * 8) = o; } }
    }
    __syncthreads();
}


constexpr int AT_K = 0, AT_V = 65536;
__device__ __forceinline__ void p_attn(const Frame& F, const bf16* qkv, const float* qg, const float* kg, bf16* OG, float* LSE) {
    const int tid = F.tid, lane = F.lane, w = F.wave, i15 = lane & 15, quad = lane >> 4, q4 = i15 >> 2, p4 = lane & 3;
    LAS unsigned char* lds = F.lds;
    int lk[4];
#pragma unroll
    for (int ks = 0; ks < 4; ++ks) lk[ks] = i15 * 256 + (((4 * ks + quad) ^ i15) << 4);
    int lv[8];
    { const int rl = 4 * quad + q4, sw = (rl & 7) << 1, ps = ((p4 & 1) << 1) | (p4 >> 1);
#pragma unroll
      for (int dt = 0; dt < 8; ++dt) lv[dt] = rl * 256 + (((2 * dt + (ps >> 1)) ^ sw) << 4) + 8 * (ps & 1); }
#define AT_NIT(it_) ((F.vcu + F.G * ((it_) / 12)) < 256)
#define AT_DECODE(it_) const int grp_ = F.vcu + F.G * ((it_) / 12), k_ = (it_) % 12, b_ = grp_ >> 7, h_ = (grp_ >> 3) & 15, o_ = grp_ & 7; \
        const int g_ = k_ >> 2, dil_ = (g_ == 0) ? 1 : (g_ == 1) ? 4 : 16; \
        const int res_ = (g_ == 0) ? 0 : (g_ == 1) ? (o_ >> 1) : (2 * o_ + ((k_ - 8) >> 1)), n_ = (g_ == 0) ? (4 * o_ + k_) : (g_ == 1) ? (4 * (o_ & 1) + (k_ - 4)) : (k_ & 1); \
        const bool first_ = (g_ == 2) ? ((k_ & 1) == 0) : ((k_ & 3) == 0); const size_t brow_ = (size_t)b_ * SEQ;
    v4u pkc[4], pvc[4], pkp[4], pvp[4], pq_[4];
#define AT_PRELOAD(it_) do { AT_DECODE(it_) \
        _Pragma("unroll") for (int i = 0; i < 4; ++i) { const int id = tid + 512 * i, j = id >> 4, ch = id & 15; \
            const bf16* src = qkv + (brow_ + (size_t)(128 * n_ + j) * dil_ + res_) * NQKV + DM + h_ * AHD + ch * 8; pkc[i] = *(const v4u*)src; pvc[i] = *(const v4u*)(src + DM); } \
        if (first_ && n_ > 0) { _Pragma("unroll") for (int i = 0; i < 4; ++i) { const int id = tid + 512 * i, j = id >> 4, ch = id & 15; \
            const bf16* src = qkv + (brow_ + (size_t)(128 * (n_ - 1) + j) * dil_ + res_) * NQKV + DM + h_ * AHD + ch * 8; pkp[i] = *(const v4u*)src; pvp[i] = *(const v4u*)(src + DM); } } \
        { const size_t qrow_ = brow_ + (size_t)(128 * n_ + 16 * w + i15) * dil_ + res_; \
          _Pragma("unroll") for (int ks = 0; ks < 4; ++ks) pq_[ks] = *(const v4u*)(qkv + qrow_ * NQKV + h_ * AHD + 32 * ks + 8 * quad); } } while (0)
    if (AT_NIT(0)) AT_PRELOAD(0);
    for (int it = 0; AT_NIT(it); ++it) {
        AT_DECODE(it)
        const int g = g_, h = h_, n = n_, dil = dil_, res = res_; const size_t brow = brow_;
        const int hcur = (n & 1) * 32768, hprev = 32768 - hcur;
        asm volatile("s_waitcnt lgkmcnt(0)" ::: "memory"); __builtin_amdgcn_s_barrier(); asm volatile("" ::: "memory");
#pragma unroll
        for (int i = 0; i < 4; ++i) { const int id = tid + 512 * i, j = id >> 4, ch = id & 15;
            *(LAS v4u*)(lds + AT_K + hcur + j * 256 + ((ch ^ (j & 15)) << 4)) = pkc[i];
            *(LAS v4u*)(lds + AT_V + hcur + j * 256 + ((ch ^ ((j & 7) << 1)) << 4)) = pvc[i]; }
        if (first_) {
#pragma unroll
            for (int i = 0; i < 4; ++i) { const int id = tid + 512 * i, j = id >> 4, ch = id & 15;
                v4u kv = pkp[i], vvv = pvp[i]; if (n == 0) { kv = (v4u){0u, 0u, 0u, 0u}; vvv = kv; }
                *(LAS v4u*)(lds + AT_K + hprev + j * 256 + ((ch ^ (j & 15)) << 4)) = kv;
                *(LAS v4u*)(lds + AT_V + hprev + j * 256 + ((ch ^ ((j & 7) << 1)) << 4)) = vvv; } }
        const size_t qrow = brow + (size_t)(128 * n + 16 * w + i15) * dil + res;
        bf16x8 qf[4];
#pragma unroll
        for (int ks = 0; ks < 4; ++ks) qf[ks] = __builtin_bit_cast(bf16x8, pq_[ks]);
        asm volatile("s_waitcnt lgkmcnt(0)" ::: "memory"); __builtin_amdgcn_s_barrier(); asm volatile("" ::: "memory");
        if (AT_NIT(it + 1)) AT_PRELOAD(it + 1);
#define AT_TOFF(T) ((((T) < 8) ? hprev : hcur) + ((T) & 7) * 4096)
        pg8::f32x4 st[9];
        { bf16x8 ka[3][4];
#pragma unroll
          for (int ks = 0; ks < 4; ++ks) { ka[0][ks] = *(const LAS bf16x8*)(lds + AT_K + AT_TOFF(w) + lk[ks]); ka[1][ks] = *(const LAS bf16x8*)(lds + AT_K + AT_TOFF(w + 1) + lk[ks]); }
#pragma unroll
          for (int jt = 0; jt < 9; ++jt) { st[jt] = (pg8::f32x4){0.f, 0.f, 0.f, 0.f};
              if (jt < 7) {
#pragma unroll
                  for (int ks = 0; ks < 4; ++ks) ka[(jt + 2) % 3][ks] = *(const LAS bf16x8*)(lds + AT_K + AT_TOFF(w + jt + 2) + lk[ks]); }
              if (n > 0 || w + jt >= 8) {
#pragma unroll
              for (int ks = 0; ks < 4; ++ks) st[jt] = __builtin_amdgcn_mfma_f32_16x16x32_bf16(ka[jt % 3][ks], qf[ks], st[jt], 0, 0, 0); }
              __builtin_amdgcn_sched_barrier(0); } }
        float mx = -INFINITY;
#pragma unroll
        for (int jt = 0; jt < 9; ++jt) { const bool tile_ok = (n > 0) || (w + jt >= 8);
#pragma unroll
            for (int e = 0; e < 4; ++e) { const int dj = 16 * jt + 4 * quad + e - i15;
                const bool ok = tile_ok && (jt != 0 || dj >= 0) && (jt != 8 || dj <= 128);
                const float s = ok ? st[jt][e] : -INFINITY; st[jt][e] = s; mx = fmaxf(mx, s); } }
        mx = fmaxf(mx, __shfl_xor(mx, 16)); mx = fmaxf(mx, __shfl_xor(mx, 32));
        float l = 0.f;
#pragma unroll
        for (int jt = 0; jt < 9; ++jt)
#pragma unroll
            for (int e = 0; e < 4; ++e) { const float p = __builtin_amdgcn_exp2f(st[jt][e] - mx); st[jt][e] = p; l += p; }
        l += __shfl_xor(l, 16); l += __shfl_xor(l, 32);
        pg8::f32x4 ot[8];
#pragma unroll
        for (int dt = 0; dt < 8; ++dt) ot[dt] = (pg8::f32x4){0.f, 0.f, 0.f, 0.f};
        { bf16x8 pb[5];
#pragma unroll
          for (int kk = 0; kk < 5; ++kk) { v4u pw; pw.x = pk2(st[2 * kk][0], st[2 * kk][1]); pw.y = pk2(st[2 * kk][2], st[2 * kk][3]);
              if (kk < 4) { pw.z = pk2(st[2 * kk + 1][0], st[2 * kk + 1][1]); pw.w = pk2(st[2 * kk + 1][2], st[2 * kk + 1][3]); } else { pw.z = 0u; pw.w = 0u; }
              pb[kk] = __builtin_bit_cast(bf16x8, pw); }
          s16x4 vf[3][4][2];
          const int t1last = (w == 7) ? 8 : 9;
#define AT_VLOAD(bt, buf) do { const int kk_ = (bt) >> 1, hf_ = (bt) & 1; const int t0_ = w + 2 * kk_, t1_ = w + ((kk_ < 4) ? (2 * kk_ + 1) : t1last); const int o0_ = AT_TOFF(t0_), o1_ = AT_TOFF(t1_); \
          _Pragma("unroll") for (int d_ = 0; d_ < 4; ++d_) { vf[buf][d_][0] = vtr((lds_cptr)(lds + AT_V + o0_ + lv[4 * hf_ + d_])); vf[buf][d_][1] = vtr((lds_cptr)(lds + AT_V + o1_ + lv[4 * hf_ + d_])); } } while (0)
          AT_VLOAD(0, 0); AT_VLOAD(1, 1);
#pragma unroll
          for (int bt = 0; bt < 10; ++bt) {
              if (bt < 8) AT_VLOAD(bt + 2, (bt + 2) % 3);
              if (n > 0 || w + 2 * (bt >> 1) + 1 >= 8) {
#pragma unroll
              for (int d = 0; d < 4; ++d) ot[4 * (bt & 1) + d] = __builtin_amdgcn_mfma_f32_16x16x32_bf16(cat8(vf[bt % 3][d][0], vf[bt % 3][d][1]), pb[bt >> 1], ot[4 * (bt & 1) + d], 0, 0, 0); }
              __builtin_amdgcn_sched_barrier(0); }
#undef AT_VLOAD
        }
#undef AT_TOFF
        { const float il = 1.f / l; const int hi32 = quad >> 1, ql = quad & 1; bf16* op = OG + ((size_t)g * MROWS + qrow) * DM + h * AHD + 16 * hi32 + 8 * ql;
#pragma unroll
          for (int dp = 0; dp < 4; ++dp) { const unsigned x0 = pk2(ot[2 * dp][0] * il, ot[2 * dp][1] * il), x1 = pk2(ot[2 * dp][2] * il, ot[2 * dp][3] * il);
              const unsigned y0 = pk2(ot[2 * dp + 1][0] * il, ot[2 * dp + 1][1] * il), y1 = pk2(ot[2 * dp + 1][2] * il, ot[2 * dp + 1][3] * il);
              const auto r0 = __builtin_amdgcn_permlane32_swap(x0, y0, false, false), r1 = __builtin_amdgcn_permlane32_swap(x1, y1, false, false);
              v4u o; o.x = r0[0]; o.y = r1[0]; o.z = r0[1]; o.w = r1[1]; *(v4u*)(op + 32 * dp) = o; }
          if (quad == 0) LSE[(qrow * AH + h) * 4 + g] = (mx + __log2f(l)) * 0.6931471805599453f; }
    }
#undef AT_NIT
#undef AT_DECODE
#undef AT_PRELOAD
    __syncthreads();
}
__device__ __forceinline__ void p_attn_combine(const Frame& F, const bf16* OG, const float* LSE, bf16* O) {
    const size_t total = (size_t)MROWS * (DM / 8), stride = (size_t)F.G * NTHREADS;
    for (size_t idx = (size_t)F.vcu * NTHREADS + F.tid; idx < total; idx += stride) {
        const int c8 = (int)(idx & 255), row = (int)(idx >> 8), h = c8 >> 4;
        const f32x4 lv = *(const f32x4*)(LSE + ((size_t)row * AH + h) * 4); const float l0 = lv[0], l1 = lv[1], l2 = lv[2];
        const float m = fmaxf(l0, fmaxf(l1, l2)); float w0 = __expf(l0 - m), w1 = __expf(l1 - m), w2 = __expf(l2 - m); const float inv = 1.f / (w0 + w1 + w2); w0 *= inv; w1 *= inv; w2 *= inv;
        const v4u a = *(const v4u*)(OG + ((size_t)0 * MROWS + row) * DM + c8 * 8), bq = *(const v4u*)(OG + ((size_t)1 * MROWS + row) * DM + c8 * 8), cq = *(const v4u*)(OG + ((size_t)2 * MROWS + row) * DM + c8 * 8);
        v4u o;
        o.x = pk2(w0 * bflo(a.x) + w1 * bflo(bq.x) + w2 * bflo(cq.x), w0 * bfhi(a.x) + w1 * bfhi(bq.x) + w2 * bfhi(cq.x));
        o.y = pk2(w0 * bflo(a.y) + w1 * bflo(bq.y) + w2 * bflo(cq.y), w0 * bfhi(a.y) + w1 * bfhi(bq.y) + w2 * bfhi(cq.y));
        o.z = pk2(w0 * bflo(a.z) + w1 * bflo(bq.z) + w2 * bflo(cq.z), w0 * bfhi(a.z) + w1 * bfhi(bq.z) + w2 * bfhi(cq.z));
        o.w = pk2(w0 * bflo(a.w) + w1 * bflo(bq.w) + w2 * bflo(cq.w), w0 * bfhi(a.w) + w1 * bfhi(bq.w) + w2 * bfhi(cq.w));
        *(v4u*)(O + (size_t)row * DM + c8 * 8) = o;
    }
}

__device__ __forceinline__ void p_gemm_bf16(const Frame& F, const bf16* A, const bf16* Bt, int N, int K, bf16* O) {
    pg8::Gemm g{A, Bt, MROWS, N, K}; pg8::EpiBf16<0> E{O, N, nullptr, 0, 0, 1.f};
    pg8::StaticOrder S; S.init(MROWS, N, F.G, (int)blockIdx.x);
    pg8::gemm_phase<pg8::EpiBf16<0>, pg8::StaticOrder, true, true>(F.lds, g, S, E);
}
template <bool RB_IN, bool RB_OUT, bool WITH_SSQ> __device__ __forceinline__ void p_gemm_res(const Frame& F, const bf16* A, const bf16* Bt, int N, int K, const void* base, void* out, float* ssq = nullptr) {
    pg8::Gemm g{A, Bt, MROWS, N, K}; pg8::EpiRes<RB_IN, RB_OUT, WITH_SSQ> E{base, out, N, ssq};
    pg8::StaticOrder S; S.init(MROWS, N, F.G, (int)blockIdx.x);
    pg8::gemm_phase<pg8::EpiRes<RB_IN, RB_OUT, WITH_SSQ>, pg8::StaticOrder, true, true>(F.lds, g, S, E);
}
__device__ __forceinline__ void p_gemm_convgate(const Frame& F, const bf16* X, const bf16* Wt, const float* cw, const float* cb, bf16* Gout, const float* ssq) {
    pg8::Gemm g{Wt, X, FFN2, MROWS, DM}; pg8::EpiConvGateT E{Gout, cw, cb, (PG8_LAS float*)(F.lds + RING_BYTES)};
    pg8::StaticOrder S; S.init_tiles(FFN2 / 256, 2 * pg8::EpiConvGateT::TPS, F.G, (int)blockIdx.x);
    { LAS float* rsl = (LAS float*)(F.lds + RING_BYTES) + 5120; const int rl = F.tid >> 1, hf = F.tid & 1;
      __syncthreads();
#pragma unroll 2
      for (int i = 0; i < 7; ++i) { pg8::Unit u; if (!S.next(i, u)) break;
          int grow = pg8::EpiConvGateT::b_row0(u.pn) + rl; grow = grow < 0 ? 0 : (grow > MROWS - 1 ? MROWS - 1 : grow);
          const float* sp = ssq + (size_t)grow * 32 + 16 * hf; const f32x4 a0 = *(const f32x4*)sp, a1 = *(const f32x4*)(sp + 4), a2 = *(const f32x4*)(sp + 8), a3 = *(const f32x4*)(sp + 12);
          float t = ((a0[0] + a0[1]) + (a0[2] + a0[3])) + ((a1[0] + a1[1]) + (a1[2] + a1[3])) + ((a2[0] + a2[1]) + (a2[2] + a2[3])) + ((a3[0] + a3[1]) + (a3[2] + a3[3]));
          t += __shfl_xor(t, 1); if (hf == 0) rsl[256 * i + rl] = __builtin_amdgcn_rsqf(t * (1.f / DM) + NORM_EPS); }
      __syncthreads(); }
    pg8::gemm_phase<pg8::EpiConvGateT, pg8::StaticOrder, true, true>(F.lds, g, S, E);
}

__device__ __forceinline__ void p_gemm_qkv(const Frame& F, const bf16* A, const bf16* Bt, const float* qg, const float* kg, bf16* O) {
    pg8::Gemm g{A, Bt, MROWS, NQKV, DM}; pg8::EpiQKV E{O, NQKV, qg, kg, (PG8_LAS float*)(F.lds + RING_BYTES), 0.08838834764831845f * 1.4426950408889634f};
    pg8::StaticOrder S; S.init(MROWS, NQKV, F.G, (int)blockIdx.x);
    pg8::gemm_phase<pg8::EpiQKV, pg8::StaticOrder, true, true>(F.lds, g, S, E);
}

constexpr int N_PHASES = 15;
__global__ void __launch_bounds__(NTHREADS, 2) mega(Args args) {
    extern __shared__ __attribute__((aligned(16))) unsigned char lds_raw[];
    Frame F; F.lds = (LAS unsigned char*)lds_raw;
    F.tid = threadIdx.x; F.lane = F.tid & 63; F.wave = __builtin_amdgcn_readfirstlane(F.tid >> 6);
    F.G = gridDim.x; { const int bx = blockIdx.x; F.vcu = (F.G % 8 == 0) ? (bx % 8) * (F.G / 8) + bx / 8 : bx; }
    volatile LAS unsigned* MISC = (volatile LAS unsigned*)(F.lds + MISC_OFF);
    static_assert(L3_END <= MISC_OFF, "LDS map");
    for (int u = F.tid; u < (LDS_BYTES - MISC_OFF) / 4; u += NTHREADS) ((LAS unsigned*)(F.lds + MISC_OFF))[u] = 0u;
    __syncthreads();
    unsigned char* ws = args.ws;
    unsigned* ctl = (unsigned*)(ws + WS_CTL);
    XcdBarrier bar = xcd_barrier_post(ctl + CW_BAR, MISC);

    const float* x = args.in[0];
    const float *attn_norm = args.in[1], *w_qkv = args.in[2], *q_gain = args.in[3], *k_gain = args.in[4], *w_o = args.in[5];
    const float *lstm_norm = args.in[6], *w_in = args.in[7], *gate_bias = args.in[8], *lconv_w = args.in[9], *lconv_b = args.in[10], *head_gain = args.in[11], *w_out = args.in[12];
    const float *ffn_norm = args.in[13], *w_up = args.in[14], *fconv_w = args.in[15], *fconv_b = args.in[16], *w_down = args.in[17];
    float* out = args.out;
    bf16 *Wqkv = (bf16*)(ws + WS_WQKV), *Wo = (bf16*)(ws + WS_WO), *Win = (bf16*)(ws + WS_WIN), *Wout = (bf16*)(ws + WS_WOUT), *Wup = (bf16*)(ws + WS_WUP), *Wdn = (bf16*)(ws + WS_WDN);
    bf16 *HN = (bf16*)(ws + WS_HN), *G = (bf16*)(ws + WS_G), *QKV = (bf16*)(ws + WS_QKV), *O = (bf16*)(ws + WS_O), *QKC = (bf16*)(ws + WS_QKC), *U = (bf16*)(ws + WS_U);
    bf16* OG = (bf16*)(ws + WS_QKC); float* LSE = (float*)(ws + WS_G);
    float* SSQ = (float*)(ws + WS_SSQ); float* GWT = (float*)(ws + WS_GWT); bf16* XR = (bf16*)(ws + WS_XR);
    float *GATES = (float*)(ws + WS_GATES), *SU = (float*)(ws + WS_SU), *SM = (float*)(ws + WS_SM), *SE = (float*)(ws + WS_SE);

    const int lo = args.ph_lo, hi = args.ph_hi;
#define IN(k) (lo <= (k) && (k) < hi)

    int ph = 0;
#ifndef PROBE_MASK
#define PROBE_MASK 0u
#endif
#define PHASE(body) do { if (IN(ph)) { body; if ((PROBE_MASK >> ph) & 1u) { body; } } if (IN(ph) && IN(ph + 1)) xcd_barrier(bar); ++ph; } while (0)
    PHASE(
        p_convert(F, w_qkv, Wqkv, DM, NQKV, NQKV);
        p_convert(F, w_o, Wo, DM, DM, DM);
        p_convert(F, w_in, Win, DM, INW, INW_MAIN);
        p_convert(F, w_up, Wup, DM, FFN2, FFN2, true, 0, 0, ffn_norm);
        p_convert(F, w_down, Wdn, FFN, DM, DM);
        p_pack_gates(F, w_in, GWT);
        p_rmsnorm<false>(F, x, attn_norm, HN, nullptr, nullptr, nullptr));
    PHASE(p_gemm_qkv(F, HN, Wqkv, q_gain, k_gain, QKV));
    PHASE(p_attn(F, QKV, q_gain, k_gain, OG, LSE));
    PHASE(p_attn_combine(F, OG, LSE, O));
    PHASE((p_gemm_res<false, true, true>(F, O, Wo, DM, DM, x, XR, SSQ)));
    PHASE(p_gemm_convgate(F, XR, Wup, fconv_w, fconv_b, G, SSQ));
    PHASE((p_gemm_res<true, true, false>(F, G, Wdn, DM, FFN, XR, XR)));
    PHASE(p_rmsnorm<true>(F, XR, lstm_norm, HN, GWT, gate_bias, GATES));
    PHASE(p_gemm_bf16(F, HN, Win, INW_MAIN, DM, QKV));
    PHASE(p_lstm_scan2(F, GATES, SU, SM, SE); p_lstm_conv(F, QKV, lconv_w, lconv_b, QKC));
    PHASE(p_lstm_state(F, QKC, QKV, SU, SM, ws + WS_CST, (float*)(ws + WS_NST));
          p_convert(F, w_up + (size_t)DM * FFN2, Wup + (size_t)FFN2 * DM, DM, FFN2, FFN2, true, F.vcu - S2_NWG, F.G - S2_NWG, ffn_norm + DM);
          p_convert(F, w_down + (size_t)FFN * DM, Wdn + (size_t)DM * FFN, FFN, DM, DM, false, F.vcu - S2_NWG, F.G - S2_NWG);
          p_convert(F, w_out, Wout, DM, DM, DM, false, F.vcu - S2_NWG, F.G - S2_NWG));
    PHASE(p_lstm_out(F, QKC, QKV, SU, SM, SE, ws + WS_CST, (const float*)(ws + WS_NST), head_gain, O));
    PHASE((p_gemm_res<true, true, true>(F, O, Wout, DM, DM, XR, XR, SSQ)));
    PHASE(p_gemm_convgate(F, XR, Wup + (size_t)FFN2 * DM, fconv_w + 3 * FFN2, fconv_b + FFN2, G, SSQ));
    PHASE((p_gemm_res<true, false, false>(F, G, Wdn + (size_t)DM * FFN, DM, FFN, XR, out)));
#undef PHASE
#undef IN
}

extern "C" void kernel_launch(void* const* d_in, const int* in_sizes, int n_in, void* d_out, int out_size, void* d_ws, size_t ws_size, hipStream_t stream) {
    static int grid = 0;
    if (grid == 0) {
        if (n_in != 18 || in_sizes[0] != MROWS * DM || out_size != MROWS * DM || ws_size < WS_END) { fprintf(stderr, "kernel_launch: unexpected problem (n_in %d, ws %zu < %zu)\n", n_in, ws_size, (size_t)WS_END); grid = -1; return; }
        int dev = 0, cus = 0, per_cu = 0;
        if (hipGetDevice(&dev) != hipSuccess || hipDeviceGetAttribute(&cus, hipDeviceAttributeMultiprocessorCount, dev) != hipSuccess) { grid = -1; return; }
        if (hipFuncSetAttribute((const void*)mega, hipFuncAttributeMaxDynamicSharedMemorySize, LDS_BYTES) != hipSuccess) { fprintf(stderr, "kernel_launch: hipFuncSetAttribute failed\n"); grid = -1; return; }
        if (hipOccupancyMaxActiveBlocksPerMultiprocessor(&per_cu, (const void*)mega, NTHREADS, LDS_BYTES) != hipSuccess || per_cu < 1) { fprintf(stderr, "kernel_launch: occupancy query says %d\n", per_cu); per_cu = 1; }
        (void)hipGetLastError();
        grid = cus;
    }
    if (grid < 0) return;
    if (hipMemsetAsync((char*)d_ws + WS_CTL, 0, CTL_ZERO_BYTES, stream) != hipSuccess) return;
    Args a; memset(&a, 0, sizeof(a));
    for (int i = 0; i < 18; ++i) a.in[i] = (const float*)d_in[i];
    a.out = (float*)d_out; a.ws = (unsigned char*)d_ws; a.ph_lo = 0; a.ph_hi = N_PHASES;
    void* kargs[] = {&a};
    hipError_t e = hipLaunchCooperativeKernel((const void*)mega, dim3(grid), dim3(NTHREADS), kargs, LDS_BYTES, stream);
    if (e != hipSuccess) { fprintf(stderr, "kernel_launch: cooperative launch failed: %s; plain launch instead\n", hipGetErrorString(e)); (void)hipGetLastError();
        hipLaunchKernelGGL(mega, dim3(grid), dim3(NTHREADS), LDS_BYTES, stream, a); }
}
```

Before: 1.831 ms.

## Split grid barriers into arrive/wait, fuse LSTM norm and gates into GEMM epilogues

```diff
diff --git a/kernel.hip b/kernel.hip
--- a/kernel.hip
+++ b/kernel.hip
@@ -69,11 +69,28 @@
                     *(u32x4*)(rowp + bj * HALF) = w; } }
     }
 };
-template <bool RB_IN, bool RB_OUT, bool WITH_SSQ> struct EpiRes {
+struct EpiBf16RS {
+    static constexpr bool PERM = true, AFTER_DRAIN = false, ACC_INIT = false;
+    static __host__ __device__ __forceinline__ int a_row0(int pm) { return pm * BM; }
+    static __host__ __device__ __forceinline__ int b_row0(int pn) { return pn * BM; }
+    bf16_t* O; int ldc; const PG8_LAS float* rsl;
+    __device__ __forceinline__ void operator()(const f32x4 (&acc)[2][2][4][2], const Unit& u, int wr, int wc, int fr, int fq, int ui) const {
+        const int row0 = u.pm * BM + wr * 64 + fr, col0 = u.pn * BM + wc * 32 + 8 * fq;
+#pragma unroll
+        for (int ai = 0; ai < 2; ++ai)
+#pragma unroll
+            for (int m = 0; m < 4; ++m) { bf16_t* rowp = O + (size_t)(row0 + ai * HALF + m * 16) * ldc + col0; const float sc = rsl[256 * ui + ai * HALF + wr * 64 + m * 16 + fr];
+#pragma unroll
+                for (int bj = 0; bj < 2; ++bj) { const f32x4 v0 = acc[ai][bj][m][0] * sc, v1 = acc[ai][bj][m][1] * sc;
+                    u32x4 w; w.x = cvt_pk_bf16(v0[0], v0[1]); w.y = cvt_pk_bf16(v0[2], v0[3]); w.z = cvt_pk_bf16(v1[0], v1[1]); w.w = cvt_pk_bf16(v1[2], v1[3]);
+                    *(u32x4*)(rowp + bj * HALF) = w; } }
+    }
+};
+template <bool RB_IN, bool RB_OUT, bool WITH_SSQ, bool WITH_GATES = false> struct EpiRes {
     static constexpr bool PERM = true, AFTER_DRAIN = false, ACC_INIT = true;
     static __host__ __device__ __forceinline__ int a_row0(int pm) { return pm * BM; }
     static __host__ __device__ __forceinline__ int b_row0(int pn) { return pn * BM; }
-    const void* base; void* out; int ldc; float* ssq;
+    const void* base; void* out; int ldc; float* ssq; const unsigned char* wgf; float* gp;
     static __device__ __forceinline__ f32x4 up2(unsigned lo, unsigned hi) { return (f32x4){__builtin_bit_cast(float, lo << 16), __builtin_bit_cast(float, lo & 0xffff0000u), __builtin_bit_cast(float, hi << 16), __builtin_bit_cast(float, hi & 0xffff0000u)}; }
     __device__ __forceinline__ void init(f32x4 (&acc)[2][2][4][2], const Unit& u, int wr, int wc, int fr, int fq) const {
         const int row0 = u.pm * BM + wr * 64 + fr, col0 = u.pn * BM + wc * 32 + 8 * fq;
@@ -88,16 +105,25 @@
     }
     __device__ __forceinline__ void operator()(const f32x4 (&acc)[2][2][4][2], const Unit& u, int wr, int wc, int fr, int fq, int ui) const {
         const int row0 = u.pm * BM + wr * 64 + fr, col0 = u.pn * BM + wc * 32 + 8 * fq;
+        bf16x8 wf[2];
+        if constexpr (WITH_GATES) {
+#pragma unroll
+            for (int bj = 0; bj < 2; ++bj) wf[bj] = *(const bf16x8*)(wgf + ((size_t)(8 * u.pn + 4 * bj + wc) * 64 + (fq * 16 + fr)) * 16); }
 #pragma unroll
         for (int ai = 0; ai < 2; ++ai)
 #pragma unroll
-            for (int m = 0; m < 4; ++m) { const size_t ro = (size_t)(row0 + ai * HALF + m * 16) * ldc + col0; float q = 0.f;
+            for (int m = 0; m < 4; ++m) { const size_t ro = (size_t)(row0 + ai * HALF + m * 16) * ldc + col0; float q = 0.f; f32x4 gd = {0.f, 0.f, 0.f, 0.f};
 #pragma unroll
                 for (int bj = 0; bj < 2; ++bj) { const size_t o = ro + bj * HALF; const f32x4 v0 = acc[ai][bj][m][0], v1 = acc[ai][bj][m][1];
-                    if constexpr (RB_OUT) { u32x4 w; w.x = cvt_pk_bf16(v0[0], v0[1]); w.y = cvt_pk_bf16(v0[2], v0[3]); w.z = cvt_pk_bf16(v1[0], v1[1]); w.w = cvt_pk_bf16(v1[2], v1[3]); *(u32x4*)((bf16_t*)out + o) = w; }
+                    if constexpr (RB_OUT) { u32x4 w; w.x = cvt_pk_bf16(v0[0], v0[1]); w.y = cvt_pk_bf16(v0[2], v0[3]); w.z = cvt_pk_bf16(v1[0], v1[1]); w.w = cvt_pk_bf16(v1[2], v1[3]); *(u32x4*)((bf16_t*)out + o) = w;
+                        if constexpr (WITH_GATES) gd = __builtin_amdgcn_mfma_f32_16x16x32_bf16(wf[bj], __builtin_bit_cast(bf16x8, w), gd, 0, 0, 0); }
                     else { *(f32x4*)((float*)out + o) = v0; *(f32x4*)((float*)out + o + 4) = v1; }
                     if constexpr (WITH_SSQ) q += ((v0[0] * v0[0] + v0[1] * v0[1]) + (v0[2] * v0[2] + v0[3] * v0[3])) + ((v1[0] * v1[0] + v1[1] * v1[1]) + (v1[2] * v1[2] + v1[3] * v1[3])); }
-                if constexpr (WITH_SSQ) { q += __shfl_xor(q, 16); q += __shfl_xor(q, 32); if (fq == 0) ssq[(size_t)(row0 + ai * HALF + m * 16) * 32 + 4 * u.pn + wc] = q; } }
+                if constexpr (WITH_SSQ) { q += __shfl_xor(q, 16); q += __shfl_xor(q, 32); if (fq == 0) ssq[(size_t)(row0 + ai * HALF + m * 16) * 32 + 4 * u.pn + wc] = q; }
+                if constexpr (WITH_GATES) {
+#pragma unroll
+                    for (int e = 0; e < 4; ++e) gd[e] += __shfl_xor(gd[e], 32);
+                    if (fq < 2) *(f32x4*)(gp + ((size_t)(row0 + ai * HALF + m * 16) * 32 + 4 * u.pn + wc) * 8 + 4 * fq) = gd; } }
     }
 };
 struct EpiQKV {
@@ -207,6 +233,8 @@
     __device__ __forceinline__ void operator()(f32x4 (&acc)[2][2][4][2], const Unit& u, int wr, int wc, int fr, int fq, int ui) const {
         const int wid = wr * 4 + wc, lane = fq * 16 + fr, seq = u.pn / TPS, tbase = (u.pn % TPS) * TSTRIDE - 2;
         PG8_LAS unsigned* tails = (PG8_LAS unsigned*)xl; PG8_LAS unsigned short* ob = (PG8_LAS unsigned short*)(xl + 2048) + wid * 512; PG8_LAS float* coef = xl + 4096; const PG8_LAS float* rsl = xl + 5120 + 256 * ui;
+        f32x4 cfv = {0.f, 0.f, 0.f, 0.f}; const int tid_ = threadIdx.x, a_ = (tid_ >> 5) & 7, c_ = tid_ & 31;
+        if (tid_ < 256) { const int up_ = a_ >> 2, j_ = a_ & 3; cfv = *(const f32x4*)((j_ < 3 ? cw + j_ * 2 * FF : cb) + up_ * FF + 128 * u.pm + 4 * c_); }
 #pragma unroll
         for (int bj = 0; bj < 2; ++bj) { const f32x4 r0 = *(const PG8_LAS f32x4*)(rsl + 128 * bj + 32 * wc + 8 * fq), r1 = *(const PG8_LAS f32x4*)(rsl + 128 * bj + 32 * wc + 8 * fq + 4);
 #pragma unroll
@@ -221,9 +249,7 @@
 #pragma unroll
                     for (int m = 0; m < 4; ++m) tails[((wid * 2 + bj) * 8 + ai * 4 + m) * 16 + fr] = cvt_pk_bf16(acc[ai][bj][m][1][2], acc[ai][bj][m][1][3]);
         }
-        { const int tid_ = threadIdx.x; if (tid_ < 256) { const int a_ = tid_ >> 5, c_ = tid_ & 31, up_ = a_ >> 2, j_ = a_ & 3;
-            const float* src = (j_ < 3 ? cw + j_ * 2 * FF : cb) + up_ * FF + 128 * u.pm + 4 * c_;
-            *(PG8_LAS f32x4*)(coef + a_ * 128 + 4 * c_) = *(const f32x4*)src; } }
+        if (tid_ < 256) *(PG8_LAS f32x4*)(coef + a_ * 128 + 4 * c_) = cfv;
         asm volatile("s_waitcnt lgkmcnt(0)" ::: "memory"); __builtin_amdgcn_s_barrier(); asm volatile("" ::: "memory");
 #pragma unroll
         for (int bj = 0; bj < 2; ++bj) {
@@ -543,6 +569,36 @@
 }
 
 
+#define XB_XSUB2(j) (3456 + 64 * (j))
+#define XB_TOP2     4480
+#define XB_SET3     1152
+__device__ __forceinline__ void xcd_arrive2(const XcdBarrier& b, const unsigned wofs = 0u) {
+    asm volatile("s_waitcnt vmcnt(0)" ::: "memory");
+    __syncthreads();
+    if (threadIdx.x == 0) {
+        unsigned* bar = b.bar;
+        __builtin_amdgcn_s_waitcnt(0);
+        unsigned nloc = b.st[0], nx = b.st[1];
+        if (nloc == 0u) { xcd_barrier_complete(bar, b.x, nloc, nx); b.st[0] = nloc; b.st[1] = nx; }
+        const unsigned old = xb_add(&bar[wofs + XB_XSUB2(b.x)], 1u);
+        if (old + 1u == nloc) {
+            __builtin_amdgcn_fence(__ATOMIC_RELEASE, "agent");
+            asm volatile("s_waitcnt vmcnt(0)" ::: "memory");
+            (void)xb_add(&bar[wofs + XB_TOP2], 1u); }
+    }
+}
+__device__ __forceinline__ void xcd_wait2(const XcdBarrier& b, const unsigned wofs = 0u) {
+    asm volatile("s_waitcnt vmcnt(0)" ::: "memory");
+    __syncthreads();
+    if (threadIdx.x == 0) {
+        unsigned* bar = b.bar; const unsigned nx = b.st[1];
+        XB_SPIN(xb_ld(&bar[wofs + XB_TOP2]) < nx, bar);
+        __builtin_amdgcn_fence(__ATOMIC_ACQUIRE, "agent");
+        asm volatile("s_waitcnt vmcnt(0)" ::: "memory");
+    }
+    __syncthreads();
+}
+
 constexpr int NWAVES = 8, NTHREADS = 512;
 constexpr int RING_BYTES = 131072;
 constexpr int MISC_OFF = 163840 - 256;
@@ -556,16 +612,17 @@
     LAS unsigned char* lds; int tid, lane, wave, vcu, G;
 };
 
-__device__ __forceinline__ void p_convert(const Frame& F, const float* W, bf16* WT, int K, int ldn, int N, bool gate_perm = false, int rank = 0, int nranks = 0, const float* kgain = nullptr) {
+template <int DEPTH = 1> __device__ __forceinline__ void p_convert(const Frame& F, const float* W, bf16* WT, int K, int ldn, int N, bool gate_perm = false, int rank0 = 0, int nranks = 0, const float* kgain = nullptr) {
     LAS float* scr = (LAS float*)(F.lds + F.wave * 16384);
-    if (nranks == 0) { nranks = F.G; rank = F.vcu; }
-    if (rank < 0 || rank >= nranks) return;
-    const int gw = rank * NWAVES + F.wave, NGW = nranks * NWAVES;
+    if (nranks == 0) nranks = F.G;
+    if (F.vcu < rank0 || F.vcu >= rank0 + nranks) return;
+    const int gw = (F.vcu - rank0) * NWAVES + F.wave, NGW = nranks * NWAVES;
     const int nblk = N / 32, items = (K / 64) * nblk;
     const LAS float* kgl = nullptr;
     if (kgain) { LAS float* gl = (LAS float*)(F.lds + NWAVES * 16384); __syncthreads();
         for (int i = F.tid; i < K / 4; i += NTHREADS) *(LAS f32x4*)(gl + 4 * i) = *(const f32x4*)(kgain + 4 * i);
         __syncthreads(); kgl = gl; }
+    if constexpr (DEPTH == 1) {
     f32x4 cur[8], nxt[8];
     if (gw < items) transpose_load(W, ldn, nblk, gw, F.lane, nxt);
     for (int it = gw; it < items; it += NGW) {
@@ -574,10 +631,26 @@
         if (it + NGW < items) transpose_load(W, ldn, nblk, it + NGW, F.lane, nxt);
         transpose_store(cur, K, nblk, WT, scr, it, F.lane, gate_perm, kgl);
     }
-}
-
-__device__ __forceinline__ void p_pack_gates(const Frame& F, const float* w_in, float* gwt) {
-    for (int id = F.vcu * NTHREADS + F.tid; id < DM * 2; id += F.G * NTHREADS) { const int k = id >> 1, hf = id & 1; *(f32x4*)(gwt + k * 8 + hf * 4) = *(const f32x4*)(w_in + (size_t)k * INW + INW_MAIN + hf * 4); }
+    } else {
+    f32x4 cur[8], n1[8], n2[8];
+    if (gw < items) transpose_load(W, ldn, nblk, gw, F.lane, n1);
+    if (gw + NGW < items) transpose_load(W, ldn, nblk, gw + NGW, F.lane, n2);
+    for (int it = gw; it < items; it += NGW) {
+#pragma unroll
+        for (int i = 0; i < 8; ++i) { cur[i] = n1[i]; n1[i] = n2[i]; }
+        if (it + 2 * NGW < items) transpose_load(W, ldn, nblk, it + 2 * NGW, F.lane, n2);
+        transpose_store(cur, K, nblk, WT, scr, it, F.lane, gate_perm, kgl);
+    }
+    }
+}
+
+__device__ __forceinline__ void p_pack_gates(const Frame& F, const float* w_in, const float* gain, unsigned char* wgf) {
+    for (int id = F.vcu * NTHREADS + F.tid; id < 64 * 64; id += F.G * NTHREADS) { const int cb = id >> 6, ln = id & 63, fq = ln >> 4, fr = ln & 15, gate = fr & 7; unsigned short h[8];
+#pragma unroll
+        for (int i = 0; i < 8; ++i) { const int c = 32 * cb + 8 * fq + i; const float v = gain[c] * w_in[(size_t)c * INW + INW_MAIN + gate]; const unsigned hi = f2bf(v);
+            h[i] = (unsigned short)((fr < 8) ? hi : f2bf(v - __builtin_bit_cast(float, hi << 16))); }
+        v4u o; o.x = h[0] | ((unsigned)h[1] << 16); o.y = h[2] | ((unsigned)h[3] << 16); o.z = h[4] | ((unsigned)h[5] << 16); o.w = h[6] | ((unsigned)h[7] << 16);
+        *(v4u*)(wgf + (size_t)id * 16) = o; }
 }
 template <bool XBF> __device__ __forceinline__ int nrm_idx(int q, int lane) { return XBF ? 2 * (64 * (q >> 1) + lane) + (q & 1) : 64 * q + lane; }
 template <bool XBF> __device__ __forceinline__ f32x4 nrm_ld(const void* x, size_t row, int q, int lane) {
@@ -736,11 +809,8 @@
     for (int r = 0; r < 16; ++r) acc[r] = 0.f;
     v4u kreg[4][2]; v4u vreg[4];
     LAS float* wtl = (LAS float*)(F.lds + 2 * S2_KBUF + 2 * S2_VBUF); LAS float* decl = wtl + SEQ; LAS float* nl = decl + 64;
-    __syncthreads();
-#pragma unroll
-    for (int i = 0; i < 8; ++i) { const int t = tid + 512 * i; wtl[t] = __expf(Ub[t] - Mb[(t & ~63) + 63]); }
-    if (tid < 64) decl[tid] = __expf((tid > 0 ? Mb[tid * 64 - 1] : 0.f) - Mb[tid * 64 + 63]);
     const int krow = tid >> 4, kch = tid & 15, vrow = tid >> 3, vch = tid & 7, nd = tid & 127, ntq = tid >> 7;
+    __syncthreads();
     float nacc = 0.f;
 #define L2_LOAD(c, sl) do { const int t0_ = (c) * 64; \
         _Pragma("unroll") for (int i_ = 0; i_ < 2; ++i_) kreg[sl][i_] = *(const v4u*)(kg + (size_t)(t0_ + krow + 32 * i_) * DM + kch * 8); \
@@ -754,8 +824,11 @@
     const int voff = (8 * hi + q4) * S2_VSTR + (32 * vbk + 16 * g1 + 4 * p4) * 2;
     unsigned char* cdst = cst + ((size_t)(bh * 64) * NSL + (2 * dvp + vbk)) * CST_SLICE + ((size_t)((4 * dkh + kbk) * 2) * 64 + lane) * 16;
     float* ndst = nst + (size_t)(bh * 64) * LDK + 128 * dkh + nd;
-    __syncthreads();
     L2_LOAD(0, 0); L2_LOAD(1, 1); L2_LOAD(2, 2); L2_LOAD(3, 3);
+#pragma unroll
+    for (int i = 0; i < 8; ++i) { const int t = tid + 512 * i; wtl[t] = __expf(Ub[t] - Mb[(t & ~63) + 63]); }
+    if (tid < 64) decl[tid] = __expf((tid > 0 ? Mb[tid * 64 - 1] : 0.f) - Mb[tid * 64 + 63]);
+    __syncthreads();
     L2_STORE(0, 0, 0);
     __syncthreads();
 #define L2_CSTORE(c_) do { unsigned char* d = cdst + (size_t)(c_) * NSL * CST_SLICE; \
@@ -789,7 +862,7 @@
 
 constexpr int L3_QSTR = 528, L3_VSTR = 1088, L3_WSTR = 144;
 constexpr int L3_Q = 0, L3_K = L3_Q + 64 * L3_QSTR, L3_V = L3_K + 64 * L3_QSTR, L3_W = L3_V + 64 * L3_VSTR, L3_SC = L3_W + 64 * L3_WSTR, L3_END = L3_SC + 8192;
-__device__ __forceinline__ void p_lstm_out(const Frame& F, const bf16* qk, const bf16* z, const float* U, const float* Mx, const float* E, const unsigned char* cst, const float* nst, const float* hgain, bf16* O) {
+__device__ __forceinline__ void p_lstm_out(const Frame& F, const XcdBarrier& bar, const bf16* qk, const bf16* z, const float* U, const float* Mx, const float* E, const unsigned char* cst, const float* nst, const float* hgain, bf16* O) {
     const int tid = F.tid, lane = F.lane, w = F.wave, hi = lane >> 5, g1 = (lane >> 4) & 1, q4 = (lane & 15) >> 2, p4 = lane & 3, l31 = lane & 31;
     LAS unsigned char* lds = F.lds;
     LAS float* sc = (LAS float*)(lds + L3_SC);
@@ -798,6 +871,12 @@
         const int bh = item >> 6, c = item & 63, b = bh >> 2, h = bh & 3, t0 = c * 64;
         const size_t row0 = (size_t)b * SEQ + t0;
         __syncthreads();
+        const unsigned char* cb = cst + ((size_t)(bh * 64 + c) * NSL + 2 * w) * CST_SLICE + (size_t)lane * 16;
+        const bool first_item = (item == F.vcu);
+        bf16x8 bfr[2][8];
+        if (!first_item) {
+#pragma unroll
+            for (int q = 0; q < 4; ++q) { bfr[0][2 * q] = *(const bf16x8*)(cb + q * 1024); bfr[0][2 * q + 1] = *(const bf16x8*)(cb + CST_SLICE + q * 1024); } }
         { v4u rq[4], rk[4], rv[8];
 #pragma unroll
           for (int i = 0; i < 4; ++i) { const int id = tid + 512 * i, r = id >> 5, ch = id & 31;
@@ -811,7 +890,7 @@
           for (int i = 0; i < 8; ++i) { const int id = tid + 512 * i, r = id >> 6, ch = id & 63; *(LAS v4u*)(lds + L3_V + r * L3_VSTR + ch * 16) = rv[i]; } }
         if (tid < 64) { const float mr = Mx[bh * SEQ + t0 + tid]; const float mp = (c > 0) ? Mx[bh * SEQ + t0 - 1] : 0.f;
             uS[tid] = U[bh * SEQ + t0 + tid]; Mrow[tid] = mr; inter[tid] = __expf(mp - mr); Erow[tid] = E[bh * SEQ + t0 + tid]; }
-        else if (tid < 128) { const int i4 = tid - 64; *(LAS f32x4*)(nvec + 4 * i4) = *(const f32x4*)(nst + (size_t)(bh * 64 + c) * LDK + 4 * i4); }
+        else if (tid < 128 && !first_item) { const int i4 = tid - 64; *(LAS f32x4*)(nvec + 4 * i4) = *(const f32x4*)(nst + (size_t)(bh * 64 + c) * LDK + 4 * i4); }
         __syncthreads();
         { const int rt = w >> 1, i15 = lane & 15, quad = lane >> 4;
 #pragma unroll
@@ -826,6 +905,11 @@
 #pragma unroll
               for (int e = 0; e < 4; ++e) { const int l_ = 16 * rt + 4 * quad + e; const float wv = (s_ <= l_) ? sacc[e] * __expf(us - Mrow[l_]) : 0.f;
                   *(LAS unsigned short*)(lds + L3_W + l_ * L3_WSTR + s_ * 2) = (unsigned short)f2bf(wv); } } }
+        if (first_item) {
+            xcd_wait2(bar, 2 * XB_SET3);
+            if (tid >= 64 && tid < 128) { const int i4 = tid - 64; *(LAS f32x4*)(nvec + 4 * i4) = *(const f32x4*)(nst + (size_t)(bh * 64 + c) * LDK + 4 * i4); }
+#pragma unroll
+            for (int q = 0; q < 4; ++q) { bfr[0][2 * q] = *(const bf16x8*)(cb + q * 1024); bfr[0][2 * q + 1] = *(const bf16x8*)(cb + CST_SLICE + q * 1024); } }
         __syncthreads();
         { const int r = tid >> 3, part = tid & 7; const v4u wv = *(const LAS v4u*)(lds + L3_W + r * L3_WSTR + part * 16);
           float rs = (bflo(wv.x) + bfhi(wv.x)) + (bflo(wv.y) + bfhi(wv.y)) + (bflo(wv.z) + bfhi(wv.z)) + (bflo(wv.w) + bfhi(wv.w)); float qn = 0.f;
@@ -841,11 +925,7 @@
             for (int bq = 0; bq < 2; ++bq)
 #pragma unroll
                 for (int r = 0; r < 16; ++r) acc[a][bq][r] = 0.f;
-        { const unsigned char* cb = cst + ((size_t)(bh * 64 + c) * NSL + 2 * w) * CST_SLICE + (size_t)lane * 16;
-          const LAS unsigned char* qa = lds + L3_Q + l31 * L3_QSTR + hi * 8;
-          bf16x8 bfr[2][8];
-#pragma unroll
-          for (int q = 0; q < 4; ++q) { bfr[0][2 * q] = *(const bf16x8*)(cb + q * 1024); bfr[0][2 * q + 1] = *(const bf16x8*)(cb + CST_SLICE + q * 1024); }
+        { const LAS unsigned char* qa = lds + L3_Q + l31 * L3_QSTR + hi * 8;
 #pragma unroll
           for (int gq = 0; gq < 4; ++gq) {
               if (gq < 3) {
@@ -911,7 +991,7 @@
 
 
 constexpr int AT_K = 0, AT_V = 65536;
-__device__ __forceinline__ void p_attn(const Frame& F, const bf16* qkv, const float* qg, const float* kg, bf16* OG, float* LSE) {
+template <int KB, int KC, bool FUSE> __device__ __forceinline__ void p_attn(const Frame& F, const XcdBarrier& bar, const bf16* qkv, const float* qg, const float* kg, bf16* OG, float* LSE, bf16* O) {
     const int tid = F.tid, lane = F.lane, w = F.wave, i15 = lane & 15, quad = lane >> 4, q4 = i15 >> 2, p4 = lane & 3;
     LAS unsigned char* lds = F.lds;
     int lk[4];
@@ -921,8 +1001,8 @@
     { const int rl = 4 * quad + q4, sw = (rl & 7) << 1, ps = ((p4 & 1) << 1) | (p4 >> 1);
 #pragma unroll
       for (int dt = 0; dt < 8; ++dt) lv[dt] = rl * 256 + (((2 * dt + (ps >> 1)) ^ sw) << 4) + 8 * (ps & 1); }
-#define AT_NIT(it_) ((F.vcu + F.G * ((it_) / 12)) < 256)
-#define AT_DECODE(it_) const int grp_ = F.vcu + F.G * ((it_) / 12), k_ = (it_) % 12, b_ = grp_ >> 7, h_ = (grp_ >> 3) & 15, o_ = grp_ & 7; \
+#define AT_NIT(it_) ((F.vcu + F.G * ((it_) / KC)) < 256)
+#define AT_DECODE(it_) const int grp_ = F.vcu + F.G * ((it_) / KC), k_ = KB + (it_) % KC, b_ = grp_ >> 7, h_ = (grp_ >> 3) & 15, o_ = grp_ & 7; \
         const int g_ = k_ >> 2, dil_ = (g_ == 0) ? 1 : (g_ == 1) ? 4 : 16; \
         const int res_ = (g_ == 0) ? 0 : (g_ == 1) ? (o_ >> 1) : (2 * o_ + ((k_ - 8) >> 1)), n_ = (g_ == 0) ? (4 * o_ + k_) : (g_ == 1) ? (4 * (o_ & 1) + (k_ - 4)) : (k_ & 1); \
         const bool first_ = (g_ == 2) ? ((k_ & 1) == 0) : ((k_ & 3) == 0); const size_t brow_ = (size_t)b_ * SEQ;
@@ -1007,18 +1087,35 @@
 #undef AT_VLOAD
         }
 #undef AT_TOFF
+        v4u oc1[4], oc2[4]; f32x4 lsev = {0.f, 0.f, 0.f, 0.f};
+        if constexpr (FUSE) { if (it == 0) xcd_wait2(bar, XB_SET3); }
+        if constexpr (FUSE) { const int hi32_ = quad >> 1, ql_ = quad & 1; const bf16* p1 = OG + ((size_t)1 * MROWS + qrow) * DM + h * AHD + 16 * hi32_ + 8 * ql_; const bf16* p2 = p1 + (size_t)MROWS * DM;
+#pragma unroll
+            for (int dp = 0; dp < 4; ++dp) { oc1[dp] = *(const v4u*)(p1 + 32 * dp); oc2[dp] = *(const v4u*)(p2 + 32 * dp); }
+            lsev = *(const f32x4*)(LSE + (qrow * AH + h) * 4); }
         { const float il = 1.f / l; const int hi32 = quad >> 1, ql = quad & 1; bf16* op = OG + ((size_t)g * MROWS + qrow) * DM + h * AHD + 16 * hi32 + 8 * ql;
 #pragma unroll
           for (int dp = 0; dp < 4; ++dp) { const unsigned x0 = pk2(ot[2 * dp][0] * il, ot[2 * dp][1] * il), x1 = pk2(ot[2 * dp][2] * il, ot[2 * dp][3] * il);
               const unsigned y0 = pk2(ot[2 * dp + 1][0] * il, ot[2 * dp + 1][1] * il), y1 = pk2(ot[2 * dp + 1][2] * il, ot[2 * dp + 1][3] * il);
               const auto r0 = __builtin_amdgcn_permlane32_swap(x0, y0, false, false), r1 = __builtin_amdgcn_permlane32_swap(x1, y1, false, false);
-              v4u o; o.x = r0[0]; o.y = r1[0]; o.z = r0[1]; o.w = r1[1]; *(v4u*)(op + 32 * dp) = o; }
-          if (quad == 0) LSE[(qrow * AH + h) * 4 + g] = (mx + __log2f(l)) * 0.6931471805599453f; }
+              v4u o; o.x = r0[0]; o.y = r1[0]; o.z = r0[1]; o.w = r1[1];
+              if constexpr (!FUSE) *(v4u*)(op + 32 * dp) = o;
+              else {
+                  const float l0 = (mx + __log2f(l)) * 0.6931471805599453f, l1 = lsev[1], l2 = lsev[2];
+                  const float mm = fmaxf(l0, fmaxf(l1, l2)); float w0 = __expf(l0 - mm), w1 = __expf(l1 - mm), w2 = __expf(l2 - mm); const float inv = 1.f / (w0 + w1 + w2); w0 *= inv; w1 *= inv; w2 *= inv;
+                  const v4u A = o, B = oc1[dp], C = oc2[dp]; v4u oo;
+                  oo.x = pk2(w0 * bflo(A.x) + w1 * bflo(B.x) + w2 * bflo(C.x), w0 * bfhi(A.x) + w1 * bfhi(B.x) + w2 * bfhi(C.x));
+                  oo.y = pk2(w0 * bflo(A.y) + w1 * bflo(B.y) + w2 * bflo(C.y), w0 * bfhi(A.y) + w1 * bfhi(B.y) + w2 * bfhi(C.y));
+                  oo.z = pk2(w0 * bflo(A.z) + w1 * bflo(B.z) + w2 * bflo(C.z), w0 * bfhi(A.z) + w1 * bfhi(B.z) + w2 * bfhi(C.z));
+                  oo.w = pk2(w0 * bflo(A.w) + w1 * bflo(B.w) + w2 * bflo(C.w), w0 * bfhi(A.w) + w1 * bfhi(B.w) + w2 * bfhi(C.w));
+                  *(v4u*)(O + (size_t)qrow * DM + h * AHD + 16 * hi32 + 8 * ql + 32 * dp) = oo; } }
+          if constexpr (!FUSE) { if (quad == 0) LSE[(qrow * AH + h) * 4 + g] = (mx + __log2f(l)) * 0.6931471805599453f; } }
     }
 #undef AT_NIT
 #undef AT_DECODE
 #undef AT_PRELOAD
     __syncthreads();
+    if constexpr (!FUSE) xcd_arrive2(bar, XB_SET3);
 }
 __device__ __forceinline__ void p_attn_combine(const Frame& F, const bf16* OG, const float* LSE, bf16* O) {
     const size_t total = (size_t)MROWS * (DM / 8), stride = (size_t)F.G * NTHREADS;
@@ -1041,22 +1138,60 @@
     pg8::StaticOrder S; S.init(MROWS, N, F.G, (int)blockIdx.x);
     pg8::gemm_phase<pg8::EpiBf16<0>, pg8::StaticOrder, true, true>(F.lds, g, S, E);
 }
-template <bool RB_IN, bool RB_OUT, bool WITH_SSQ> __device__ __forceinline__ void p_gemm_res(const Frame& F, const bf16* A, const bf16* Bt, int N, int K, const void* base, void* out, float* ssq = nullptr) {
-    pg8::Gemm g{A, Bt, MROWS, N, K}; pg8::EpiRes<RB_IN, RB_OUT, WITH_SSQ> E{base, out, N, ssq};
-    pg8::StaticOrder S; S.init(MROWS, N, F.G, (int)blockIdx.x);
-    pg8::gemm_phase<pg8::EpiRes<RB_IN, RB_OUT, WITH_SSQ>, pg8::StaticOrder, true, true>(F.lds, g, S, E);
+struct StaticOrderWait : pg8::StaticOrder { const XcdBarrier* xb; unsigned wofs; mutable bool waited;
+    __device__ __forceinline__ void a_ready(const pg8::Unit&) const { if (!waited) { xcd_wait2(*xb, wofs); waited = true; } } };
+template <bool RB_IN, bool RB_OUT, bool WITH_SSQ, bool WITH_GATES = false> __device__ __forceinline__ void p_gemm_res(const Frame& F, const XcdBarrier& bar, unsigned wofs, const bf16* A, const bf16* Bt, int N, int K, const void* base, void* out, float* ssq = nullptr, const unsigned char* wgf = nullptr, float* gp = nullptr) {
+    pg8::Gemm g{A, Bt, MROWS, N, K}; pg8::EpiRes<RB_IN, RB_OUT, WITH_SSQ, WITH_GATES> E{base, out, N, ssq, wgf, gp};
+    StaticOrderWait S; S.init(MROWS, N, F.G, (int)blockIdx.x); S.xb = &bar; S.wofs = wofs; S.waited = false;
+    pg8::gemm_phase<pg8::EpiRes<RB_IN, RB_OUT, WITH_SSQ, WITH_GATES>, StaticOrderWait, true, true>(F.lds, g, S, E);
+    if (!S.waited) xcd_wait2(bar, wofs);
+}
+__device__ __forceinline__ void p_gemm_win(const Frame& F, const bf16* X, const bf16* Wt, bf16* Z, const float* ssq, const float* gp, const float* gate_bias, float* gates) {
+    pg8::Gemm g{X, Wt, MROWS, INW_MAIN, DM}; LAS float* rsl = (LAS float*)(F.lds + RING_BYTES);
+    pg8::EpiBf16RS E{Z, INW_MAIN, (const PG8_LAS float*)rsl};
+    pg8::StaticOrder S; S.init(MROWS, INW_MAIN, F.G, (int)blockIdx.x);
+    __syncthreads();
+    { const int rl = F.tid >> 1, hf = F.tid & 1;
+      f32x4 sa[7][4]; bool uv[7];
+#pragma unroll
+      for (int i = 0; i < 7; ++i) { pg8::Unit u; uv[i] = S.next(i, u); if (!uv[i]) u.pm = 0;
+          const float* sp = ssq + (size_t)(u.pm * 256 + rl) * 32 + 16 * hf;
+#pragma unroll
+          for (int j = 0; j < 4; ++j) sa[i][j] = *(const f32x4*)(sp + 4 * j); }
+#pragma unroll
+      for (int i = 0; i < 7; ++i) { const f32x4 a0 = sa[i][0], a1 = sa[i][1], a2 = sa[i][2], a3 = sa[i][3];
+          float t = ((a0[0] + a0[1]) + (a0[2] + a0[3])) + ((a1[0] + a1[1]) + (a1[2] + a1[3])) + ((a2[0] + a2[1]) + (a2[2] + a2[3])) + ((a3[0] + a3[1]) + (a3[2] + a3[3]));
+          t += __shfl_xor(t, 1); if (hf == 0 && uv[i]) rsl[256 * i + rl] = __builtin_amdgcn_rsqf(t * (1.f / DM) + NORM_EPS); } }
+    for (int row = F.vcu * 32 + (F.tid >> 4); row < MROWS; row += F.G * 32) {
+        const int pt = F.tid & 15; const float* pp = gp + ((size_t)row * 32 + 2 * pt) * 8; const f32x4 p0 = *(const f32x4*)pp, p1 = *(const f32x4*)(pp + 4), p2 = *(const f32x4*)(pp + 8), p3 = *(const f32x4*)(pp + 12);
+        const f32x2 sq = *(const f32x2*)(ssq + (size_t)row * 32 + 2 * pt);
+        float gsum[8], st = row16_sum(sq.x + sq.y);
+#pragma unroll
+        for (int e = 0; e < 4; ++e) { gsum[e] = row16_sum(p0[e] + p2[e]); gsum[4 + e] = row16_sum(p1[e] + p3[e]); }
+        const float rstd = __builtin_amdgcn_rsqf(st * (1.f / DM) + NORM_EPS);
+        if (pt < 8) { float r = gsum[0];
+#pragma unroll
+            for (int q = 1; q < 8; ++q) r = (pt == q) ? gsum[q] : r;
+            gates[(size_t)row * 8 + pt] = r * rstd + gate_bias[pt]; } }
+    __syncthreads();
+    pg8::gemm_phase<pg8::EpiBf16RS, pg8::StaticOrder, true, true>(F.lds, g, S, E);
 }
 __device__ __forceinline__ void p_gemm_convgate(const Frame& F, const bf16* X, const bf16* Wt, const float* cw, const float* cb, bf16* Gout, const float* ssq) {
     pg8::Gemm g{Wt, X, FFN2, MROWS, DM}; pg8::EpiConvGateT E{Gout, cw, cb, (PG8_LAS float*)(F.lds + RING_BYTES)};
     pg8::StaticOrder S; S.init_tiles(FFN2 / 256, 2 * pg8::EpiConvGateT::TPS, F.G, (int)blockIdx.x);
     { LAS float* rsl = (LAS float*)(F.lds + RING_BYTES) + 5120; const int rl = F.tid >> 1, hf = F.tid & 1;
       __syncthreads();
-#pragma unroll 2
-      for (int i = 0; i < 7; ++i) { pg8::Unit u; if (!S.next(i, u)) break;
+      f32x4 sa[7][4]; bool uv[7];
+#pragma unroll
+      for (int i = 0; i < 7; ++i) { pg8::Unit u; uv[i] = S.next(i, u); if (!uv[i]) u.pn = 0;
           int grow = pg8::EpiConvGateT::b_row0(u.pn) + rl; grow = grow < 0 ? 0 : (grow > MROWS - 1 ? MROWS - 1 : grow);
-          const float* sp = ssq + (size_t)grow * 32 + 16 * hf; const f32x4 a0 = *(const f32x4*)sp, a1 = *(const f32x4*)(sp + 4), a2 = *(const f32x4*)(sp + 8), a3 = *(const f32x4*)(sp + 12);
+          const float* sp = ssq + (size_t)grow * 32 + 16 * hf;
+#pragma unroll
+          for (int j = 0; j < 4; ++j) sa[i][j] = *(const f32x4*)(sp + 4 * j); }
+#pragma unroll
+      for (int i = 0; i < 7; ++i) { const f32x4 a0 = sa[i][0], a1 = sa[i][1], a2 = sa[i][2], a3 = sa[i][3];
           float t = ((a0[0] + a0[1]) + (a0[2] + a0[3])) + ((a1[0] + a1[1]) + (a1[2] + a1[3])) + ((a2[0] + a2[1]) + (a2[2] + a2[3])) + ((a3[0] + a3[1]) + (a3[2] + a3[3]));
-          t += __shfl_xor(t, 1); if (hf == 0) rsl[256 * i + rl] = __builtin_amdgcn_rsqf(t * (1.f / DM) + NORM_EPS); }
+          t += __shfl_xor(t, 1); if (hf == 0 && uv[i]) rsl[256 * i + rl] = __builtin_amdgcn_rsqf(t * (1.f / DM) + NORM_EPS); }
       __syncthreads(); }
     pg8::gemm_phase<pg8::EpiConvGateT, pg8::StaticOrder, true, true>(F.lds, g, S, E);
 }
@@ -1067,7 +1202,7 @@
     pg8::gemm_phase<pg8::EpiQKV, pg8::StaticOrder, true, true>(F.lds, g, S, E);
 }
 
-constexpr int N_PHASES = 15;
+constexpr int N_PHASES = 14;
 __global__ void __launch_bounds__(NTHREADS, 2) mega(Args args) {
     extern __shared__ __attribute__((aligned(16))) unsigned char lds_raw[];
     Frame F; F.lds = (LAS unsigned char*)lds_raw;
@@ -1100,31 +1235,41 @@
 #define PROBE_MASK 0u
 #endif
 #define PHASE(body) do { if (IN(ph)) { body; if ((PROBE_MASK >> ph) & 1u) { body; } } if (IN(ph) && IN(ph + 1)) xcd_barrier(bar); ++ph; } while (0)
-    PHASE(
+    if (IN(ph)) {
         p_convert(F, w_qkv, Wqkv, DM, NQKV, NQKV);
+        p_rmsnorm<false>(F, x, attn_norm, HN, nullptr, nullptr, nullptr);
+        xcd_arrive2(bar);
         p_convert(F, w_o, Wo, DM, DM, DM);
-        p_convert(F, w_in, Win, DM, INW, INW_MAIN);
+        p_convert(F, w_in, Win, DM, INW, INW_MAIN, false, 0, 0, lstm_norm);
         p_convert(F, w_up, Wup, DM, FFN2, FFN2, true, 0, 0, ffn_norm);
         p_convert(F, w_down, Wdn, FFN, DM, DM);
-        p_pack_gates(F, w_in, GWT);
-        p_rmsnorm<false>(F, x, attn_norm, HN, nullptr, nullptr, nullptr));
+        p_pack_gates(F, w_in, lstm_norm, ws + WS_GWT);
+        xcd_wait2(bar);
+    }
+    ++ph;
     PHASE(p_gemm_qkv(F, HN, Wqkv, q_gain, k_gain, QKV));
-    PHASE(p_attn(F, QKV, q_gain, k_gain, OG, LSE));
-    PHASE(p_attn_combine(F, OG, LSE, O));
-    PHASE((p_gemm_res<false, true, true>(F, O, Wo, DM, DM, x, XR, SSQ)));
-    PHASE(p_gemm_convgate(F, XR, Wup, fconv_w, fconv_b, G, SSQ));
-    PHASE((p_gemm_res<true, true, false>(F, G, Wdn, DM, FFN, XR, XR)));
-    PHASE(p_rmsnorm<true>(F, XR, lstm_norm, HN, GWT, gate_bias, GATES));
-    PHASE(p_gemm_bf16(F, HN, Win, INW_MAIN, DM, QKV));
+    if (IN(ph)) p_attn<4, 8, false>(F, bar, QKV, q_gain, k_gain, OG, LSE, O);
+    ++ph;
+    if (IN(ph)) { p_attn<0, 4, true>(F, bar, QKV, q_gain, k_gain, OG, LSE, O); xcd_arrive2(bar, 3 * XB_SET3); }
+    ++ph;
+    PHASE((p_gemm_res<false, true, true>(F, bar, 3 * XB_SET3, O, Wo, DM, DM, x, XR, SSQ)));
+    if (IN(ph)) { p_gemm_convgate(F, XR, Wup, fconv_w, fconv_b, G, SSQ); xcd_arrive2(bar, 4 * XB_SET3); }
+    ++ph;
+    PHASE((p_gemm_res<true, true, true, true>(F, bar, 4 * XB_SET3, G, Wdn, DM, FFN, XR, XR, SSQ, ws + WS_GWT, (float*)(ws + WS_HN))));
+    PHASE(p_gemm_win(F, XR, Win, QKV, SSQ, (const float*)(ws + WS_HN), gate_bias, GATES));
     PHASE(p_lstm_scan2(F, GATES, SU, SM, SE); p_lstm_conv(F, QKV, lconv_w, lconv_b, QKC));
-    PHASE(p_lstm_state(F, QKC, QKV, SU, SM, ws + WS_CST, (float*)(ws + WS_NST));
-          p_convert(F, w_up + (size_t)DM * FFN2, Wup + (size_t)FFN2 * DM, DM, FFN2, FFN2, true, F.vcu - S2_NWG, F.G - S2_NWG, ffn_norm + DM);
-          p_convert(F, w_down + (size_t)FFN * DM, Wdn + (size_t)DM * FFN, FFN, DM, DM, false, F.vcu - S2_NWG, F.G - S2_NWG);
-          p_convert(F, w_out, Wout, DM, DM, DM, false, F.vcu - S2_NWG, F.G - S2_NWG));
-    PHASE(p_lstm_out(F, QKC, QKV, SU, SM, SE, ws + WS_CST, (const float*)(ws + WS_NST), head_gain, O));
-    PHASE((p_gemm_res<true, true, true>(F, O, Wout, DM, DM, XR, XR, SSQ)));
-    PHASE(p_gemm_convgate(F, XR, Wup + (size_t)FFN2 * DM, fconv_w + 3 * FFN2, fconv_b + FFN2, G, SSQ));
-    PHASE((p_gemm_res<true, false, false>(F, G, Wdn + (size_t)DM * FFN, DM, FFN, XR, out)));
+    if (IN(ph)) { p_lstm_state(F, QKC, QKV, SU, SM, ws + WS_CST, (float*)(ws + WS_NST));
+          p_convert<2>(F, w_up + (size_t)DM * FFN2, Wup + (size_t)FFN2 * DM, DM, FFN2, FFN2, true, S2_NWG, F.G - S2_NWG, ffn_norm + DM);
+          p_convert<2>(F, w_down + (size_t)FFN * DM, Wdn + (size_t)DM * FFN, FFN, DM, DM, false, S2_NWG, F.G - S2_NWG);
+          p_convert<2>(F, w_out, Wout, DM, DM, DM, false, S2_NWG, F.G - S2_NWG);
+          xcd_arrive2(bar, 2 * XB_SET3); }
+    ++ph;
+    if (IN(ph)) { p_lstm_out(F, bar, QKC, QKV, SU, SM, SE, ws + WS_CST, (const float*)(ws + WS_NST), head_gain, O); xcd_arrive2(bar, 5 * XB_SET3); }
+    ++ph;
+    PHASE((p_gemm_res<true, true, true>(F, bar, 5 * XB_SET3, O, Wout, DM, DM, XR, XR, SSQ)));
+    if (IN(ph)) { p_gemm_convgate(F, XR, Wup + (size_t)FFN2 * DM, fconv_w + 3 * FFN2, fconv_b + FFN2, G, SSQ); xcd_arrive2(bar, 6 * XB_SET3); }
+    ++ph;
+    PHASE((p_gemm_res<true, false, false>(F, bar, 6 * XB_SET3, G, Wdn + (size_t)DM * FFN, DM, FFN, XR, out)));
 #undef PHASE
 #undef IN
 }
```

Measured after the change: 1.778 ms, median of 3. 2.9% less time.
